# Kernel tuning notes

Hardware: AMD Instinct MI355X
Metric: run time of the kernel (lower is better)

The kernel has to match this reference:

```python
"""Hybrid decoder layer: macaron SwiGLU pair around a gated parallel token-mixing block.

One layer computes
  x <- x + 1/2 * SwiGLU_1(RMSNorm(x))
  h  = RMSNorm(x)
  one combined projection h @ w_in -> [stick-breaking q,k,v | dilated q,k,v | memory-attn q | 3 branch gates]
  A: stick-breaking attention (6 heads, strictly causal, no softmax, no positions)
  B: LongNet dilated sliding-window softmax attention (3 groups x 2 heads with (w,d) = (128,1),(512,4),(2048,16)),
     QK-norm + shared T5 relative bias; the groups are combined per position by their softmax denominators
  C: cross-attention into 256 memory tokens (4 heads, QK-norm)
  each branch -> D_MODEL, merged by per-channel sigmoid gates from h, then one output projection
  x <- x + merged @ w_out
  x <- x + 1/2 * SwiGLU_2(RMSNorm(x))
Inputs: x (BATCH, SEQ, D_MODEL), mem (BATCH, 256, D_MODEL), weights. Output: (BATCH, SEQ, D_MODEL).
"""
import math
import jax
import jax.numpy as jnp
from jax import lax
import numpy as np

D_MODEL = 1024
BATCH = 4
SEQ = 8192
DEPTH = 1

HEAD_DIM = 64
N_SB_HEADS = 6
DIL_GROUPS = ((128, 1), (512, 4), (2048, 16))
HG = 2
N_DIL_HEADS = HG * len(DIL_GROUPS)
N_X_HEADS = 4
N_MEM = 256
D_FF = 2816
N_BUCKETS = 32
MAX_DISTANCE = 2048
Q_BLOCK = 128
EPS = 1e-6
N_BRANCH = 3
SB_W = N_SB_HEADS * HEAD_DIM
DIL_W = N_DIL_HEADS * HEAD_DIM
DIL_OUT_W = HG * HEAD_DIM
X_W = N_X_HEADS * HEAD_DIM
IN_COLS = 3 * SB_W + 3 * DIL_W + X_W + N_BRANCH * D_MODEL


def _rmsnorm(x, g):
    xf = x.astype(jnp.float32)
    y = xf * lax.rsqrt(jnp.mean(xf * xf, axis=-1, keepdims=True) + EPS)
    return (y * g.astype(jnp.float32)).astype(x.dtype)


def _swiglu(h, w_gu, w_down):
    a, b = jnp.split(h @ w_gu, 2, axis=-1)
    return (jax.nn.silu(a) * b) @ w_down


def _t5_bucket(dist):
    max_exact = N_BUCKETS // 2
    nf = jnp.maximum(dist, 1).astype(jnp.float32)
    large = max_exact + (jnp.log(nf / max_exact) / math.log(MAX_DISTANCE / max_exact)
                         * (N_BUCKETS - max_exact)).astype(jnp.int32)
    large = jnp.minimum(large, N_BUCKETS - 1)
    return jnp.where(dist < max_exact, dist, large)


def _stick_breaking(q, k, v):
    B, S, H, Dh = q.shape
    scale = 1.0 / math.sqrt(Dh)
    s_pos = jnp.arange(S, dtype=jnp.int32)

    def block(t0):
        qb = lax.dynamic_slice_in_dim(q, t0, Q_BLOCK, axis=1)
        z = jnp.einsum('bqhd,bkhd->bhqk', qb, k).astype(jnp.float32) * scale
        t = t0 + jnp.arange(Q_BLOCK, dtype=jnp.int32)
        causal = (s_pos[None, :] < t[:, None])[None, None]
        log_beta = jax.nn.log_sigmoid(z)
        log_keep = jnp.where(causal, jax.nn.log_sigmoid(-z), 0.0)
        after = lax.cumsum(log_keep, axis=3, reverse=True) - log_keep
        a = jnp.where(causal, jnp.exp(log_beta + after), 0.0)
        return jnp.einsum('bhqk,bkhd->bqhd', a.astype(v.dtype), v)

    starts = jnp.arange(S // Q_BLOCK, dtype=jnp.int32) * Q_BLOCK
    o = lax.map(block, starts)
    return o.transpose(1, 0, 2, 3, 4).reshape(B, S, H * Dh)


def _dilated_attention(q, k, v, rel_bias):
    B, S, _, Dh = q.shape
    qs = [q[:, :, g * HG:(g + 1) * HG] for g in range(len(DIL_GROUPS))]
    ks = [k[:, :, g * HG:(g + 1) * HG] for g in range(len(DIL_GROUPS))]
    vs = [v[:, :, g * HG:(g + 1) * HG] for g in range(len(DIL_GROUPS))]
    dists, biases = [], []
    for g, (w, d) in enumerate(DIL_GROUPS):
        dist = d * jnp.arange(w // d + 1, dtype=jnp.int32)
        dists.append(dist)
        tbl = rel_bias[:, g * HG:(g + 1) * HG].astype(jnp.float32)
        biases.append(tbl[_t5_bucket(dist)].T)

    def block(t0):
        t = t0 + jnp.arange(Q_BLOCK, dtype=jnp.int32)
        outs, lses = [], []
        for g in range(len(DIL_GROUPS)):
            qb = lax.dynamic_slice_in_dim(qs[g], t0, Q_BLOCK, axis=1)
            idx = t[:, None] - dists[g][None, :]
            valid = idx >= 0
            idx = jnp.maximum(idx, 0)
            kg = ks[g][:, idx]
            vg = vs[g][:, idx]
            logits = jnp.einsum('bqhd,bqkhd->bhqk', qb, kg).astype(jnp.float32)
            logits = logits + biases[g][None, :, None, :]
            logits = jnp.where(valid[None, None], logits, -jnp.inf)
            lse = jax.nn.logsumexp(logits, axis=-1)
            p = jnp.exp(logits - lse[..., None])
            outs.append(jnp.einsum('bhqk,bqkhd->bqhd', p.astype(vg.dtype), vg).astype(jnp.float32))
            lses.append(lse)
        wts = jax.nn.softmax(jnp.stack(lses, axis=0), axis=0)
        wts = wts.transpose(0, 1, 3, 2)[..., None]
        o = jnp.sum(wts * jnp.stack(outs, axis=0), axis=0)
        return o.astype(q.dtype).reshape(B, Q_BLOCK, HG * Dh)

    starts = jnp.arange(S // Q_BLOCK, dtype=jnp.int32) * Q_BLOCK
    o = lax.map(block, starts)
    return o.transpose(1, 0, 2, 3).reshape(B, S, HG * Dh)


def _memory_attention(q, mk, mv):
    B, S, H, Dh = q.shape
    logits = jnp.einsum('bshd,bmhd->bhsm', q, mk).astype(jnp.float32)
    p = jax.nn.softmax(logits, axis=-1)
    o = jnp.einsum('bhsm,bmhd->bshd', p.astype(mv.dtype), mv)
    return o.reshape(B, S, H * Dh)


def setup_inputs(seed: int = 0) -> dict:
    key = jax.random.key(seed)
    ks = jax.random.split(key, 24)
    f32 = jnp.float32

    def w(k, shape, fan_in, mult=1.0):
        return jax.random.normal(k, shape, f32) * (mult * fan_in ** -0.5)

    def gain(k, shape):
        return 1.0 + 0.05 * jax.random.normal(k, shape, f32)

    return {
        "x": jax.random.normal(ks[0], (BATCH, SEQ, D_MODEL), f32),
        "mem": jax.random.normal(ks[1], (BATCH, N_MEM, D_MODEL), f32),
        "rel_bias": 0.2 * jax.random.normal(ks[2], (N_BUCKETS, N_DIL_HEADS), f32),
        "ffn1_norm": gain(ks[3], (DEPTH, D_MODEL)),
        "ffn1_w_gu": w(ks[4], (DEPTH, D_MODEL, 2 * D_FF), D_MODEL),
        "ffn1_w_down": w(ks[5], (DEPTH, D_FF, D_MODEL), D_FF),
        "mix_norm": gain(ks[6], (DEPTH, D_MODEL)),
        "mem_norm": gain(ks[7], (DEPTH, D_MODEL)),
        "w_in": w(ks[8], (DEPTH, D_MODEL, IN_COLS), D_MODEL),
        "w_mem_kv": w(ks[9], (DEPTH, D_MODEL, 2 * X_W), D_MODEL),
        "dil_q_gain": gain(ks[10], (DEPTH, HEAD_DIM)),
        "dil_k_gain": gain(ks[11], (DEPTH, HEAD_DIM)),
        "x_q_gain": gain(ks[12], (DEPTH, HEAD_DIM)),
        "x_k_gain": gain(ks[13], (DEPTH, HEAD_DIM)),
        "w_br_sb": w(ks[14], (DEPTH, SB_W, D_MODEL), SB_W),
        "w_br_dil": w(ks[15], (DEPTH, DIL_OUT_W, D_MODEL), DIL_OUT_W),
        "w_br_x": w(ks[16], (DEPTH, X_W, D_MODEL), X_W),
        "w_out": w(ks[17], (DEPTH, D_MODEL, D_MODEL), D_MODEL),
        "ffn2_norm": gain(ks[18], (DEPTH, D_MODEL)),
        "ffn2_w_gu": w(ks[19], (DEPTH, D_MODEL, 2 * D_FF), D_MODEL),
        "ffn2_w_down": w(ks[20], (DEPTH, D_FF, D_MODEL), D_FF),
    }


def reference(x, mem, rel_bias, ffn1_norm, ffn1_w_gu, ffn1_w_down, mix_norm, mem_norm, w_in,
              w_mem_kv, dil_q_gain, dil_k_gain, x_q_gain, x_k_gain, w_br_sb, w_br_dil, w_br_x,
              w_out, ffn2_norm, ffn2_w_gu, ffn2_w_down):
    B, S, D = x.shape
    M = mem.shape[1]
    scale = 1.0 / math.sqrt(HEAD_DIM)
    split_at = [int(i) for i in np.cumsum([SB_W, SB_W, SB_W, DIL_W, DIL_W, DIL_W, X_W])]
    for l in range(DEPTH):
        x = x + 0.5 * _swiglu(_rmsnorm(x, ffn1_norm[l]), ffn1_w_gu[l], ffn1_w_down[l])

        h = _rmsnorm(x, mix_norm[l])
        proj = h @ w_in[l]
        q_sb, k_sb, v_sb, q_d, k_d, v_d, q_x, gates = jnp.split(proj, split_at, axis=-1)

        o_sb = _stick_breaking(q_sb.reshape(B, S, N_SB_HEADS, HEAD_DIM),
                               k_sb.reshape(B, S, N_SB_HEADS, HEAD_DIM),
                               v_sb.reshape(B, S, N_SB_HEADS, HEAD_DIM))

        qd = _rmsnorm(q_d.reshape(B, S, N_DIL_HEADS, HEAD_DIM), dil_q_gain[l]) * scale
        kd = _rmsnorm(k_d.reshape(B, S, N_DIL_HEADS, HEAD_DIM), dil_k_gain[l])
        o_dil = _dilated_attention(qd, kd, v_d.reshape(B, S, N_DIL_HEADS, HEAD_DIM), rel_bias)

        mn = _rmsnorm(mem, mem_norm[l])
        mk, mv = jnp.split(mn @ w_mem_kv[l], 2, axis=-1)
        mk = _rmsnorm(mk.reshape(B, M, N_X_HEADS, HEAD_DIM), x_k_gain[l])
        mv = mv.reshape(B, M, N_X_HEADS, HEAD_DIM)
        qx = _rmsnorm(q_x.reshape(B, S, N_X_HEADS, HEAD_DIM), x_q_gain[l]) * scale
        o_x = _memory_attention(qx, mk, mv)

        g = jax.nn.sigmoid(gates.astype(jnp.float32)).reshape(B, S, N_BRANCH, D).astype(x.dtype)
        merged = (g[:, :, 0] * (o_sb @ w_br_sb[l])
                  + g[:, :, 1] * (o_dil @ w_br_dil[l])
                  + g[:, :, 2] * (o_x @ w_br_x[l]))
        x = x + merged @ w_out[l]

        x = x + 0.5 * _swiglu(_rmsnorm(x, ffn2_norm[l]), ffn2_w_gu[l], ffn2_w_down[l])
    return x
```

## Files before the change

### kernel.hip

```cpp
#include <hip/hip_runtime.h>
#include <cstdint>
#include <cstdio>

constexpr int NB = 4, S = 8192, D = 1024, M = NB * S;
constexpr int FF = 2816, NGU = 2 * FF;
constexpr int HD = 64;
constexpr int NQKV = 2560, NGATE = 3072, INCOLS = NQKV + NGATE;
constexpr int NMEM = 256, MROWS = NB * NMEM;
constexpr int NOC = 768;
constexpr float EPS = 1e-6f;
constexpr float LOG2E = 1.4426950408889634f;
constexpr float QSCALE = 0.125f * LOG2E;

typedef unsigned short bf16_t;
__device__ __forceinline__ float bf2f(bf16_t v) { return __uint_as_float(((unsigned)v) << 16); }
__device__ __forceinline__ bf16_t f2bf(float f) { unsigned u = __float_as_uint(f); return (bf16_t)((u + 0x7fffu + ((u >> 16) & 1u)) >> 16); }

constexpr size_t MiB = 1u << 20;
constexpr size_t WS_CTL = 0, CTL_ZERO_BYTES = 1 * MiB;
constexpr size_t WS_SS1 = 256 * 1024, WS_SS2 = 384 * 1024, WS_RSTD0 = 512 * 1024, WS_BIAS = 768 * 1024;
constexpr size_t WS_WGU1 = 2 * MiB, WS_WD1 = 13 * MiB, WS_WIN = 19 * MiB, WS_WGU2 = 30 * MiB, WS_WD2 = 41 * MiB, WS_WOUT = 47 * MiB, WS_WSB = 49 * MiB  , WS_WDIL = 51 * MiB, WS_WX = 52 * MiB, WS_WSB2 = 53 * MiB;
constexpr size_t WS_MK = 54 * MiB, WS_MVT = 55 * MiB;
constexpr size_t WS_XB = 64 * MiB;
constexpr size_t WS_BIG = 128 * MiB;
constexpr size_t WS_G = 288 * MiB;
constexpr size_t WS_END = 480 * MiB;
static_assert(WS_WGU1 + (size_t)NGU * D * 2 <= WS_WD1 && WS_WD1 + (size_t)D * FF * 2 <= WS_WIN && WS_WIN + (size_t)INCOLS * D * 2 <= WS_WGU2 && WS_WGU2 + (size_t)NGU * D * 2 <= WS_WD2 &&
              WS_WD2 + (size_t)D * FF * 2 <= WS_WOUT && WS_WOUT + (size_t)D * D * 2 <= WS_WSB && WS_XB + (size_t)M * D * 2 <= WS_BIG && WS_BIG + (size_t)M * NQKV * 2 <= WS_G && WS_G + (size_t)M * NGATE * 2 <= WS_END, "d_ws map");

__device__ const unsigned char T5B[3][129] = {
 {0,1,2,3,4,5,6,7,8,9,10,11,12,13,14,15,16,16,16,16,16,16,17,17,17,17,17,17,17,17,18,18,18,18,18,18,18,18,18,18,19,19,19,19,19,19,19,19,19,19,19,19,19,19,20,20,20,20,20,20,20,20,20,20,20,20,20,20,20,20,20,20,20,21,21,21,21,21,21,21,21,21,21,21,21,21,21,21,21,21,21,21,21,21,21,21,21,21,21,22,22,22,22,22,22,22,22,22,22,22,22,22,22,22,22,22,22,22,22,22,22,22,22,22,22,22,22,22,22},
 {0,4,8,12,16,16,17,17,18,18,19,19,19,19,20,20,20,20,20,21,21,21,21,21,21,22,22,22,22,22,22,22,22,22,23,23,23,23,23,23,23,23,23,23,23,23,24,24,24,24,24,24,24,24,24,24,24,24,24,24,24,24,25,25,25,25,25,25,25,25,25,25,25,25,25,25,25,25,25,25,25,25,25,26,26,26,26,26,26,26,26,26,26,26,26,26,26,26,26,26,26,26,26,26,26,26,26,26,26,26,26,26,26,27,27,27,27,27,27,27,27,27,27,27,27,27,27,27,27},
 {0,16,18,19,20,21,21,22,22,23,23,23,24,24,24,24,25,25,25,25,25,26,26,26,26,26,26,26,26,27,27,27,27,27,27,27,27,27,27,28,28,28,28,28,28,28,28,28,28,28,28,28,29,29,29,29,29,29,29,29,29,29,29,29,29,29,29,29,29,29,30,30,30,30,30,30,30,30,30,30,30,30,30,30,30,30,30,30,30,30,30,30,30,30,30,31,31,31,31,31,31,31,31,31,31,31,31,31,31,31,31,31,31,31,31,31,31,31,31,31,31,31,31,31,31,31,31,31,31}};

struct Ptrs {
    const float *x, *mem, *rel_bias, *ffn1_norm, *ffn1_w_gu, *ffn1_w_down, *mix_norm, *mem_norm, *w_in, *w_mem_kv,
                *dil_q_gain, *dil_k_gain, *x_q_gain, *x_k_gain, *w_br_sb, *w_br_dil, *w_br_x, *w_out, *ffn2_norm, *ffn2_w_gu, *ffn2_w_down;
    float* out; unsigned char* ws;
};

namespace nv {
__global__ void __launch_bounds__(256) rowprep(const float* x, bf16_t* XB, float* RSTD) {
    const int row = blockIdx.x * 4 + (threadIdx.x >> 6), lane = threadIdx.x & 63;
    const float* xr = x + (size_t)row * D; float s = 0.f;
    for (int c = lane; c < D; c += 64) { const float v = xr[c]; s += v * v; XB[(size_t)row * D + c] = f2bf(v); }
    for (int o = 1; o < 64; o <<= 1) s += __shfl_xor(s, o);
    if (lane == 0) RSTD[row] = 1.0f / sqrtf(s * (1.0f / D) + EPS);
}
__global__ void bias_tab(const float* rel_bias, float* BIAS) {
    const int i = threadIdx.x; if (i >= 129) return;
    for (int g = 0; g < 3; ++g) for (int hh = 0; hh < 2; ++hh) BIAS[(g * 2 + hh) * 129 + i] = rel_bias[T5B[g][i] * 6 + g * 2 + hh] * LOG2E;
}
__device__ __forceinline__ void tile_mm(float (&acc)[4][4], const bf16_t* A, int lda, const float* W, int ldw, int wcol, const float* gain, int K, int row0, float* sA, float* sB) {
    const int tid = threadIdx.x, ty = tid >> 4, tx = tid & 15;
    for (int k0 = 0; k0 < K; k0 += 16) {
        { const int r = tid >> 2, kk = (tid & 3) * 4; const bf16_t* ap = A + (size_t)(row0 + r) * lda + k0 + kk;
          for (int i = 0; i < 4; ++i) sA[(kk + i) * 65 + r] = bf2f(ap[i]); }
        { const int k = tid >> 4, n = (tid & 15) * 4; const float g = gain ? gain[k0 + k] : 1.0f; const float* wp = W + (size_t)(k0 + k) * ldw + wcol + n;
          for (int j = 0; j < 4; ++j) sB[k * 64 + n + j] = wp[j] * g; }
        __syncthreads();
#pragma unroll
        for (int k = 0; k < 16; ++k) { float a[4], b[4];
#pragma unroll
            for (int i = 0; i < 4; ++i) a[i] = sA[k * 65 + ty * 4 + i];
#pragma unroll
            for (int j = 0; j < 4; ++j) b[j] = sB[k * 64 + tx * 4 + j];
#pragma unroll
            for (int i = 0; i < 4; ++i)
#pragma unroll
                for (int j = 0; j < 4; ++j) acc[i][j] += a[i] * b[j]; }
        __syncthreads();
    }
}
#define NV_TILE_DECL __shared__ float sA[16 * 65]; __shared__ float sB[16 * 64]; const int tid = threadIdx.x, ty = tid >> 4, tx = tid & 15; const int row0 = blockIdx.y * 64, col0 = blockIdx.x * 64;
#define NV_ZERO(a) for (int i = 0; i < 4; ++i) for (int j = 0; j < 4; ++j) a[i][j] = 0.f;

__global__ void __launch_bounds__(256) ffn_up(const bf16_t* A, const float* W, const float* gain, const float* RSTD, const float* SS, bf16_t* H) {
    NV_TILE_DECL; float a[4][4], b[4][4]; NV_ZERO(a); NV_ZERO(b);
    tile_mm(a, A, D, W, NGU, col0, gain, D, row0, sA, sB);
    tile_mm(b, A, D, W, NGU, FF + col0, gain, D, row0, sA, sB);
    for (int i = 0; i < 4; ++i) { const int row = row0 + ty * 4 + i; const float r = RSTD ? RSTD[row] : 1.0f / sqrtf(SS[row] * (1.0f / D) + EPS);
        for (int j = 0; j < 4; ++j) { const float av = a[i][j] * r, bv = b[i][j] * r; const float h = av / (1.0f + __expf(-av)) * bv; H[(size_t)row * FF + col0 + tx * 4 + j] = f2bf(h); } }
}
__global__ void __launch_bounds__(256) gemm_res(const bf16_t* A, int lda, int K, const float* W, const float* res, float alpha, float* out, bf16_t* XB, float* SS) {
    NV_TILE_DECL; float a[4][4]; NV_ZERO(a);
    tile_mm(a, A, lda, W, D, col0, nullptr, K, row0, sA, sB);
    for (int i = 0; i < 4; ++i) { const int row = row0 + ty * 4 + i; float s = 0.f;
        for (int j = 0; j < 4; ++j) { const size_t o = (size_t)row * D + col0 + tx * 4 + j; const float v = res[o] + alpha * a[i][j]; out[o] = v; if (XB) XB[o] = f2bf(v); s += v * v; }
        if (SS) { s += __shfl_xor(s, 1); s += __shfl_xor(s, 2); s += __shfl_xor(s, 4); s += __shfl_xor(s, 8); if (tx == 0) atomicAdd(SS + row, s); } }
}
__global__ void __launch_bounds__(256) win(const bf16_t* A, const float* W, const float* gain, const float* SS, const float* gq, const float* gk, const float* gxq, bf16_t* QKV, bf16_t* G) {
    NV_TILE_DECL; float a[4][4]; NV_ZERO(a);
    tile_mm(a, A, D, W, INCOLS, col0, gain, D, row0, sA, sB);
    const int head = col0 / 64;
    for (int i = 0; i < 4; ++i) { const int row = row0 + ty * 4 + i; const float r = 1.0f / sqrtf(SS[row] * (1.0f / D) + EPS); float s = 0.f;
        for (int j = 0; j < 4; ++j) { a[i][j] *= r; s += a[i][j] * a[i][j]; }
        s += __shfl_xor(s, 1); s += __shfl_xor(s, 2); s += __shfl_xor(s, 4); s += __shfl_xor(s, 8);
        const float hr = 1.0f / sqrtf(s * (1.0f / HD) + EPS);
        for (int j = 0; j < 4; ++j) { const int d = tx * 4 + j; float v = a[i][j];
            if (head >= 40) { G[(size_t)row * NGATE + (col0 - NQKV) + d] = f2bf(1.0f / (1.0f + __expf(-v))); continue; }
            if (head < 6) v *= QSCALE;
            else if (head >= 18 && head < 24) v = v * hr * gq[d] * QSCALE;
            else if (head >= 24 && head < 30) v = v * hr * gk[d];
            else if (head >= 36) v = v * hr * gxq[d] * QSCALE;
            QKV[(size_t)row * NQKV + col0 + d] = f2bf(v); } }
}
__global__ void __launch_bounds__(512) memkv(const float* mem, const float* gmem, const float* W, const float* gxk, bf16_t* MK, bf16_t* MVT) {
    __shared__ float sx[D]; __shared__ float red[8];
    const int row = blockIdx.x, tid = threadIdx.x, lane = tid & 63, w = tid >> 6; float s = 0.f;
    for (int c = tid; c < D; c += 512) { const float v = mem[(size_t)row * D + c]; s += v * v; sx[c] = v * gmem[c]; }
    for (int o = 1; o < 64; o <<= 1) s += __shfl_xor(s, o);
    if (lane == 0) red[w] = s; __syncthreads();
    float tot = 0.f; for (int i = 0; i < 8; ++i) tot += red[i];
    const float r = 1.0f / sqrtf(tot * (1.0f / D) + EPS);
    float acc = 0.f; for (int k = 0; k < D; ++k) acc += sx[k] * W[(size_t)k * 512 + tid];
    acc *= r;
    const int b = row / NMEM, m = row % NMEM, head = w & 3, d = lane;
    if (w < 4) { float q = acc * acc; for (int o = 1; o < 64; o <<= 1) q += __shfl_xor(q, o);
        MK[(size_t)row * 256 + head * 64 + d] = f2bf(acc / sqrtf(q * (1.0f / HD) + EPS) * gxk[d]); }
    else MVT[((size_t)(b * 4 + head) * 64 + d) * NMEM + m] = f2bf(acc);
}
__device__ __forceinline__ void load_row64(float (&v)[64], const bf16_t* p) {
    const uint4* p4 = (const uint4*)p;
#pragma unroll
    for (int i = 0; i < 8; ++i) { const uint4 u = p4[i]; const unsigned w[4] = {u.x, u.y, u.z, u.w};
#pragma unroll
        for (int j = 0; j < 4; ++j) { v[i * 8 + j * 2] = __uint_as_float(w[j] << 16); v[i * 8 + j * 2 + 1] = __uint_as_float(w[j] & 0xffff0000u); } }
}
__global__ void __launch_bounds__(64) sb_attn(const bf16_t* QKV, bf16_t* OC) {
    const int t = blockIdx.x * 64 + threadIdx.x, h = blockIdx.y, b = blockIdx.z;
    float q[64], o[64]; load_row64(q, QKV + (size_t)(b * S + t) * NQKV + h * 64);
#pragma unroll
    for (int d = 0; d < 64; ++d) o[d] = 0.f;
    float after = 0.f;
    for (int s = blockIdx.x * 64 + 62; s >= 0; --s) {
        const bf16_t* kp = QKV + (size_t)(b * S + s) * NQKV + 384 + h * 64; const bf16_t* vp = kp + 384;
        float kv[64]; load_row64(kv, kp); float z = 0.f;
#pragma unroll
        for (int d = 0; d < 64; ++d) z += q[d] * kv[d];
        const float e = exp2f(-fabsf(z)), l2 = log2f(1.0f + e), sp = fmaxf(z, 0.f) + l2, lb = z - sp;
        const bool on = s < t; const float a = on ? exp2f(lb + after) : 0.f; if (on) after -= sp;
        load_row64(kv, vp);
#pragma unroll
        for (int d = 0; d < 64; ++d) o[d] += a * kv[d];
    }
    bf16_t* op = OC + (size_t)(b * S + t) * NOC + h * 64;
#pragma unroll
    for (int d = 0; d < 64; ++d) op[d] = f2bf(o[d]);
}
__global__ void __launch_bounds__(64) dil_attn(const bf16_t* QKV, const float* BIAS, bf16_t* OC) {
    const int t = blockIdx.x * 64 + threadIdx.x, hh = blockIdx.y, b = blockIdx.z;
    float o[64];
#pragma unroll
    for (int d = 0; d < 64; ++d) o[d] = 0.f;
    float mx = -1e30f, Z = 0.f;
    for (int g = 0; g < 3; ++g) { const int dl = g == 0 ? 1 : (g == 1 ? 4 : 16); const int head = g * 2 + hh;
        float q[64]; load_row64(q, QKV + (size_t)(b * S + t) * NQKV + 1152 + head * 64);
        for (int i = 0; i <= 128; ++i) { const int pos = t - dl * i; if (pos < 0) break;
            const bf16_t* kp = QKV + (size_t)(b * S + pos) * NQKV + 1536 + head * 64; float kv[64]; load_row64(kv, kp); float z = 0.f;
#pragma unroll
            for (int d = 0; d < 64; ++d) z += q[d] * kv[d];
            z += BIAS[(g * 2 + hh) * 129 + i];
            const float mn = fmaxf(mx, z), al = exp2f(mx - mn), p = exp2f(z - mn); mx = mn; Z = Z * al + p;
            load_row64(kv, kp + 384);
#pragma unroll
            for (int d = 0; d < 64; ++d) o[d] = o[d] * al + p * kv[d]; } }
    const float rz = 1.0f / Z; bf16_t* op = OC + (size_t)(b * S + t) * NOC + 384 + hh * 64;
#pragma unroll
    for (int d = 0; d < 64; ++d) op[d] = f2bf(o[d] * rz);
}
__global__ void __launch_bounds__(64) mem_attn(const bf16_t* QKV, const bf16_t* MK, const bf16_t* MVT, bf16_t* OC) {
    const int t = blockIdx.x * 64 + threadIdx.x, head = blockIdx.y, b = blockIdx.z;
    float q[64], o[64]; load_row64(q, QKV + (size_t)(b * S + t) * NQKV + 2304 + head * 64);
#pragma unroll
    for (int d = 0; d < 64; ++d) o[d] = 0.f;
    float mx = -1e30f, Z = 0.f;
    for (int m = 0; m < NMEM; ++m) { float kv[64]; load_row64(kv, MK + (size_t)(b * NMEM + m) * 256 + head * 64); float z = 0.f;
#pragma unroll
        for (int d = 0; d < 64; ++d) z += q[d] * kv[d];
        const float mn = fmaxf(mx, z), al = exp2f(mx - mn), p = exp2f(z - mn); mx = mn; Z = Z * al + p;
#pragma unroll
        for (int d = 0; d < 64; ++d) o[d] = o[d] * al + p * bf2f(MVT[((size_t)(b * 4 + head) * 64 + d) * NMEM + m]); }
    const float rz = 1.0f / Z; bf16_t* op = OC + (size_t)(b * S + t) * NOC + 512 + head * 64;
#pragma unroll
    for (int d = 0; d < 64; ++d) op[d] = f2bf(o[d] * rz);
}
__global__ void __launch_bounds__(256) merge(const bf16_t* OC, const float* Wsb, const float* Wdil, const float* Wx, bf16_t* G) {
    NV_TILE_DECL; float a0[4][4], a1[4][4], a2[4][4]; NV_ZERO(a0); NV_ZERO(a1); NV_ZERO(a2);
    tile_mm(a0, OC, NOC, Wsb, D, col0, nullptr, 384, row0, sA, sB);
    tile_mm(a1, OC + 384, NOC, Wdil, D, col0, nullptr, 128, row0, sA, sB);
    tile_mm(a2, OC + 512, NOC, Wx, D, col0, nullptr, 256, row0, sA, sB);
    for (int i = 0; i < 4; ++i) { const int row = row0 + ty * 4 + i;
        for (int j = 0; j < 4; ++j) { bf16_t* gp = G + (size_t)row * NGATE + col0 + tx * 4 + j;
            const float v = bf2f(gp[0]) * a0[i][j] + bf2f(gp[D]) * a1[i][j] + bf2f(gp[2 * D]) * a2[i][j]; gp[0] = f2bf(v); } }
}
}

namespace pg8 {
#define PG8_LAS __attribute__((address_space(3)))
typedef short bf16x8 __attribute__((ext_vector_type(8)));
typedef float f32x4 __attribute__((ext_vector_type(4)));
typedef float f32x2 __attribute__((ext_vector_type(2)));
typedef unsigned u32x4 __attribute__((ext_vector_type(4)));
typedef unsigned u32x2 __attribute__((ext_vector_type(2)));
constexpr int BM = 256, BK = 64, HALF = 128, HTB = HALF * BK * 2  , STAGE_BYTES = 8 * HTB, NXCD = 8, WGM = 8;

__host__ __device__ __forceinline__ int lds_byte(int r, int c) { const int st = (r >> 4) * 2 + (c >> 5), rr = r & 15, cc = c & 31, ob = rr * 64 + cc * 2; return st * 1024 + (ob ^ (((ob >> 9) & 1) << 5)); }
__host__ __device__ __forceinline__ void stage_rc(int b, int& R, int& C) { const int st = b / 1024, sb = b % 1024, swz = sb ^ (((sb >> 9) & 1) << 5); R = (st >> 1) * 16 + swz / 64; C = (st & 1) * 32 + (swz % 64) / 2; }
__host__ __device__ __forceinline__ int perm32(int rho) { const int n = rho >> 4, i = rho & 15; return 8 * (i >> 2) + 4 * n + (i & 3); }

struct Unit { int pm, pn; };
struct Gemm { const bf16_t* A; const bf16_t* Bt; int M, N, K, lda; };

struct StaticOrder {
    int nM, nN, nwg, G, c;
    __host__ __device__ void init(int M_, int N_, int G_, int c_) { nM = M_ / BM; nN = N_ / BM; nwg = nM * nN; G = G_; c = c_; }
    __host__ __device__ bool next(int i, Unit& u) const {
        const long L = (long)i * G + c; if (L >= nwg) return false;
        int wgid = (int)L; { const int q = nwg / NXCD, r = nwg % NXCD, xcd = wgid % NXCD, off = wgid / NXCD; wgid = (xcd < r ? xcd * (q + 1) : r * (q + 1) + (xcd - r) * q) + off; }
        const int nig = WGM * nN, gid = wgid / nig, fm = gid * WGM, gsz = (nM - fm) < WGM ? (nM - fm) : WGM;
        u.pm = fm + ((wgid % nig) % gsz); u.pn = (wgid % nig) / gsz; return true;
    }
};

typedef float f32x2_t __attribute__((ext_vector_type(2))); typedef __bf16 bf16x2_t __attribute__((ext_vector_type(2)));
__device__ __forceinline__ unsigned cvt_pk_bf16(float lo, float hi) { const f32x2_t v = {lo, hi}; return __builtin_bit_cast(unsigned, __builtin_convertvector(v, bf16x2_t)); }
__device__ __forceinline__ float fast_sigmoid(float v) { return __builtin_amdgcn_rcpf(1.0f + __builtin_amdgcn_exp2f(-LOG2E * v)); }
__device__ __forceinline__ float row_rstd(const float* rstd, const float* ss, int row) { return rstd ? rstd[row] : __builtin_amdgcn_rsqf(ss[row] * (1.0f / D) + EPS); }

struct EpiFfnUp {
    static constexpr bool PERM = true, FOLD = false, EPI_TWICE = false, EPI_DRY = false;
    bf16_t* H; const float* rstd; const float* ss;
    __device__ __forceinline__ void operator()(const f32x4 (&acc)[2][2][4][2], const Unit& u, int wr, int wc, int fr, int fq) const {
        const int row0 = u.pm * BM + wr * 64 + fr, col0 = u.pn * 128 + wc * 32 + 8 * fq;
#pragma unroll
        for (int ai = 0; ai < 2; ++ai)
#pragma unroll
            for (int m = 0; m < 4; ++m) { const int row = row0 + ai * HALF + m * 16; const float r = row_rstd(rstd, ss, row); float h[8];
#pragma unroll
                for (int n = 0; n < 2; ++n)
#pragma unroll
                    for (int i = 0; i < 4; ++i) { const float a = acc[ai][0][m][n][i] * r, b = acc[ai][1][m][n][i] * r; h[n * 4 + i] = a * fast_sigmoid(a) * b; }
                u32x4 w; w.x = cvt_pk_bf16(h[0], h[1]); w.y = cvt_pk_bf16(h[2], h[3]); w.z = cvt_pk_bf16(h[4], h[5]); w.w = cvt_pk_bf16(h[6], h[7]);
                *(u32x4*)(H + (size_t)row * FF + col0) = w; }
    }
};
template <bool RES_BF16, bool OUT_F32, bool OUT_BF16> struct EpiRes {
    static constexpr bool PERM = false, FOLD = false, EPI_TWICE = false, EPI_DRY = false;
    const float* resf; const bf16_t* resb; float* out; bf16_t* xb; float* ss; float alpha;
    __device__ __forceinline__ void operator()(const f32x4 (&acc)[2][2][4][2], const Unit& u, int wr, int wc, int fr, int fq) const {
        const int row0 = u.pm * BM + wr * 64 + fr, col0 = u.pn * BM + wc * 32 + 4 * fq;
#pragma unroll
        for (int ai = 0; ai < 2; ++ai)
#pragma unroll
            for (int m = 0; m < 4; ++m) { const int row = row0 + ai * HALF + m * 16; const size_t off = (size_t)row * D + col0; float s = 0.f; f32x4 rv[2][2];
#pragma unroll
                for (int bj = 0; bj < 2; ++bj)
#pragma unroll
                    for (int n = 0; n < 2; ++n) {
                        if (RES_BF16) { const u32x2 w = *(const u32x2*)(resb + off + bj * HALF + n * 16);
                            rv[bj][n] = (f32x4){__uint_as_float(w.x << 16), __uint_as_float(w.x & 0xffff0000u), __uint_as_float(w.y << 16), __uint_as_float(w.y & 0xffff0000u)}; }
                        else rv[bj][n] = *(const f32x4*)(resf + off + bj * HALF + n * 16); }
#pragma unroll
                for (int bj = 0; bj < 2; ++bj)
#pragma unroll
                    for (int n = 0; n < 2; ++n) { const f32x4 o = rv[bj][n] + acc[ai][bj][m][n] * alpha;
                        if (OUT_F32) *(f32x4*)(out + off + bj * HALF + n * 16) = o;
                        s += (o[0] * o[0] + o[1] * o[1]) + (o[2] * o[2] + o[3] * o[3]);
                        if (OUT_BF16) { u32x2 w; w.x = cvt_pk_bf16(o[0], o[1]); w.y = cvt_pk_bf16(o[2], o[3]); *(u32x2*)(xb + off + bj * HALF + n * 16) = w; } }
                if (ss) { s += __shfl_xor(s, 16); s += __shfl_xor(s, 32); if (fq == 0) atomicAdd(ss + row, s); }
                asm volatile("" ::: "memory"); }
    }
};
struct EpiWin {
    static constexpr bool PERM = true, FOLD = false, EPI_TWICE = false, EPI_DRY = false;
    bf16_t* QKV; bf16_t* G; const float* ss1; const float *gq, *gk, *gxq; bf16_t* dry; bf16_t* drybase;
    __device__ __forceinline__ void operator()(const f32x4 (&acc)[2][2][4][2], const Unit& u, int wr, int wc, int fr, int fq) const {
        const int row0 = u.pm * BM + wr * 64 + fr;
        if (u.pn >= 10) {
            const int col0 = (u.pn - 10) * BM + wc * 64 + 8 * fq;
#pragma unroll
            for (int ai = 0; ai < 2; ++ai)
#pragma unroll
                for (int m = 0; m < 4; ++m) { const int row = row0 + ai * HALF + m * 16; const float r = row_rstd(nullptr, ss1, row);
#pragma unroll
                    for (int bj = 0; bj < 2; ++bj) { const f32x4 v0 = acc[ai][bj][m][0] * r, v1 = acc[ai][bj][m][1] * r; u32x4 w;
                        w.x = cvt_pk_bf16(fast_sigmoid(v0[0]), fast_sigmoid(v0[1])); w.y = cvt_pk_bf16(fast_sigmoid(v0[2]), fast_sigmoid(v0[3]));
                        w.z = cvt_pk_bf16(fast_sigmoid(v1[0]), fast_sigmoid(v1[1])); w.w = cvt_pk_bf16(fast_sigmoid(v1[2]), fast_sigmoid(v1[3]));
                        *(u32x4*)(dry ? dry + ((fr + 16 * fq) * 8) : G + (size_t)row * NGATE + col0 + bj * 32) = w; } }
            return;
        }
        const int head = 4 * u.pn + wc;
        const bool norm = (head >= 18 && head < 30) || head >= 36;
        const float* gain = (head >= 18 && head < 24) ? gq : (head >= 24 && head < 30) ? gk : (head >= 36) ? gxq : nullptr;
        const float cs = (head < 6 || (head >= 18 && head < 24) || head >= 36) ? QSCALE : 1.0f;
        f32x4 mul[2][2];
#pragma unroll
        for (int bj = 0; bj < 2; ++bj)
#pragma unroll
            for (int n = 0; n < 2; ++n) { f32x4 g = {1.f, 1.f, 1.f, 1.f}; if (gain) g = *(const f32x4*)(gain + 32 * bj + 8 * fq + 4 * n); mul[bj][n] = g * cs; }
#pragma unroll
        for (int ai = 0; ai < 2; ++ai)
#pragma unroll
            for (int m = 0; m < 4; ++m) { const int row = row0 + ai * HALF + m * 16; const float r = row_rstd(nullptr, ss1, row); f32x4 v[2][2]; float s = 0.f;
#pragma unroll
                for (int bj = 0; bj < 2; ++bj)
#pragma unroll
                    for (int n = 0; n < 2; ++n) { v[bj][n] = acc[ai][bj][m][n] * r; const f32x4 t = v[bj][n]; s += (t[0] * t[0] + t[1] * t[1]) + (t[2] * t[2] + t[3] * t[3]); }
                float hr = 1.0f;
                if (norm) { s += __shfl_xor(s, 16); s += __shfl_xor(s, 32); hr = __builtin_amdgcn_rsqf(s * (1.0f / HD) + EPS); }
#pragma unroll
                for (int bj = 0; bj < 2; ++bj) { const f32x4 v0 = v[bj][0] * mul[bj][0] * hr, v1 = v[bj][1] * mul[bj][1] * hr; u32x4 w;
                    w.x = cvt_pk_bf16(v0[0], v0[1]); w.y = cvt_pk_bf16(v0[2], v0[3]); w.z = cvt_pk_bf16(v1[0], v1[1]); w.w = cvt_pk_bf16(v1[2], v1[3]);
                    *(u32x4*)(dry ? dry + ((fr + 16 * fq) * 8) : QKV + (size_t)row * NQKV + head * 64 + bj * 32 + 8 * fq) = w; } }
    }
};
template <int STEP> struct EpiBranch {
    static constexpr bool PERM = false, FOLD = false, EPI_TWICE = false, EPI_DRY = false;
    bf16_t* G; bf16_t* macc;
    static __device__ __forceinline__ f32x4 up4(u32x2 w) { return (f32x4){__uint_as_float(w.x << 16), __uint_as_float(w.x & 0xffff0000u), __uint_as_float(w.y << 16), __uint_as_float(w.y & 0xffff0000u)}; }
    __device__ __forceinline__ void operator()(const f32x4 (&acc)[2][2][4][2], const Unit& u, int wr, int wc, int fr, int fq) const {
        const int row0 = u.pm * BM + wr * 64 + fr, col0 = u.pn * BM + wc * 32 + 4 * fq;
#pragma unroll
        for (int ai = 0; ai < 2; ++ai)
#pragma unroll
            for (int m = 0; m < 4; ++m) { const int row = row0 + ai * HALF + m * 16;
#pragma unroll
                for (int bj = 0; bj < 2; ++bj)
#pragma unroll
                    for (int n = 0; n < 2; ++n) { const int col = col0 + bj * HALF + n * 16; bf16_t* gp = G + (size_t)row * NGATE + col; bf16_t* mp = macc + (size_t)row * D + col;
                        f32x4 v = up4(*(const u32x2*)(gp + STEP * D)) * acc[ai][bj][m][n];
                        if (STEP > 0) v += up4(*(const u32x2*)mp);
                        u32x2 w; w.x = cvt_pk_bf16(v[0], v[1]); w.y = cvt_pk_bf16(v[2], v[3]);
                        if (STEP < 2) *(u32x2*)mp = w; else *(u32x2*)gp = w; }
                asm volatile("" ::: "memory"); }
    }
};
struct EpiMerge {
    static constexpr bool PERM = false, FOLD = true, EPI_TWICE = false, EPI_DRY = false;
    static constexpr int F1 = 6, F2 = 8, NT = 12;
    bf16_t* G;
    static __device__ __forceinline__ f32x4 ldg(const bf16_t* p) { const u32x2 w = *(const u32x2*)p;
        f32x4 g = {__uint_as_float(w.x << 16), __uint_as_float(w.x & 0xffff0000u), __uint_as_float(w.y << 16), __uint_as_float(w.y & 0xffff0000u)};
#pragma unroll
        for (int i = 0; i < 4; ++i) g[i] = fmaxf(g[i], 1e-20f);
        return g; }
    __device__ __forceinline__ void fold(f32x4 (&acc)[2][2][4][2], const Unit& u, int step, int wr, int wc, int fr, int fq) const {
        int ln; asm volatile("v_mbcnt_lo_u32_b32 %0, -1, 0\n\tv_mbcnt_hi_u32_b32 %0, -1, %0" : "=v"(ln));
        const int row0 = u.pm * BM + wr * 64 + (ln & 15), col0 = u.pn * BM + wc * 32 + 4 * (ln >> 4);
#pragma unroll
        for (int ai = 0; ai < 2; ++ai)
#pragma unroll
            for (int m = 0; m < 4; ++m) { const bf16_t* gp = G + (unsigned)((row0 + ai * HALF + m * 16) * NGATE + col0 + step * D);
#pragma unroll
                for (int bj = 0; bj < 2; ++bj)
#pragma unroll
                    for (int n = 0; n < 2; ++n) { const f32x4 ga = ldg(gp + bj * HALF + n * 16), gb = ldg(gp + D + bj * HALF + n * 16); f32x4 r;
#pragma unroll
                        for (int i = 0; i < 4; ++i) r[i] = ga[i] * __builtin_amdgcn_rcpf(gb[i]);
                        acc[ai][bj][m][n] *= r; }
                asm volatile("" ::: "memory"); }
    }
    __device__ __forceinline__ void operator()(const f32x4 (&acc)[2][2][4][2], const Unit& u, int wr, int wc, int fr, int fq) const {
        int ln; asm volatile("v_mbcnt_lo_u32_b32 %0, -1, 0\n\tv_mbcnt_hi_u32_b32 %0, -1, %0" : "=v"(ln));
        const int row0 = u.pm * BM + wr * 64 + (ln & 15), col0 = u.pn * BM + wc * 32 + 4 * (ln >> 4);
#pragma unroll
        for (int ai = 0; ai < 2; ++ai)
#pragma unroll
            for (int m = 0; m < 4; ++m) { bf16_t* gp = G + (unsigned)((row0 + ai * HALF + m * 16) * NGATE + col0);
#pragma unroll
                for (int bj = 0; bj < 2; ++bj)
#pragma unroll
                    for (int n = 0; n < 2; ++n) { const f32x4 v = acc[ai][bj][m][n] * ldg(gp + 2 * D + bj * HALF + n * 16);
                        u32x2 w; w.x = cvt_pk_bf16(v[0], v[1]); w.y = cvt_pk_bf16(v[2], v[3]); *(u32x2*)(gp + bj * HALF + n * 16) = w; }
                asm volatile("" ::: "memory"); }
    }
};

template <class Epi, class Sched>
__device__ __forceinline__ void gemm_phase(PG8_LAS unsigned char* lds, const Gemm g, const Sched& S, const Epi& E, const int wid  ) {
    int lane; asm volatile("v_mbcnt_lo_u32_b32 %0, -1, 0\n\tv_mbcnt_hi_u32_b32 %0, -1, %0" : "=v"(lane));
    const int tid = wid * 64 + lane, wr = wid >> 2, wc = wid & 3, fr = lane & 15, fq = lane >> 4;
    const int K = g.K, nt = K / BK, lda = g.lda;
    unsigned voffA[2], voffB[2];
#pragma unroll
    for (int i = 0; i < 2; ++i) { int R, C; stage_rc(tid * 16 + i * 8192, R, C); const int Rb = Epi::PERM ? ((R & ~31) + perm32(R & 31)) : R;
        voffA[i] = (unsigned)(R * lda + C) * 2u; voffB[i] = (unsigned)(Rb * K + C) * 2u; }
    const size_t kstep = (size_t)(BK * 2);
    const size_t hsA = (size_t)HALF * lda * 2, hsB = (size_t)HALF * K * 2;
    const size_t tsA = 2 * hsA, tsB = 2 * hsB;
    const unsigned ldsw = (unsigned)wid * 1024u;
    const int aoff = lds_byte(wr * 64 + fr, fq * 8), boff = lds_byte(wc * 32 + fr, fq * 8);
#define PG8_SA(b, h) (((b) * 2 + (h)) * HTB)
#define PG8_SB(b, h) ((4 + (b) * 2 + (h)) * HTB)
#define PG8_STAGE(bufoff, gbase, voff) do { _Pragma("unroll") for (int _i = 0; _i < 2; ++_i) \
        __builtin_amdgcn_global_load_lds((const unsigned*)((const char*)(gbase) + (voff)[_i]), (PG8_LAS unsigned*)(lds + (bufoff) + ldsw + _i * 8192), 16, 0, 0); } while (0)
    PG8_LAS const unsigned char* ldsA = lds + aoff; PG8_LAS const unsigned char* ldsB = lds + 4 * HTB + boff;
    asm volatile("" : "+v"(ldsA), "+v"(ldsB));
#define PG8_LDA(dst, b, h) do { _Pragma("unroll") for (int m = 0; m < 4; ++m) _Pragma("unroll") for (int k = 0; k < 2; ++k) dst[m][k] = *(const PG8_LAS bf16x8*)(ldsA + ((b) * 2 + (h)) * HTB + m * 2048 + k * 1024); } while (0)
#define PG8_LDB(dst, b, h) do { _Pragma("unroll") for (int n = 0; n < 2; ++n) _Pragma("unroll") for (int k = 0; k < 2; ++k) dst[n][k] = *(const PG8_LAS bf16x8*)(ldsB + ((b) * 2 + (h)) * HTB + n * 2048 + k * 1024); } while (0)
#define PG8_MMA(ai, bj, At, Bt) do { __builtin_amdgcn_s_setprio(1); _Pragma("unroll") for (int m = 0; m < 4; ++m) _Pragma("unroll") for (int n = 0; n < 2; ++n) _Pragma("unroll") for (int k = 0; k < 2; ++k) \
        acc[ai][bj][m][n] = __builtin_amdgcn_mfma_f32_16x16x32_bf16(Bt[n][k], At[m][k], acc[ai][bj][m][n], 0, 0, 0); __builtin_amdgcn_s_setprio(0); } while (0)
#define PG8_WAIT_V(n) asm volatile("s_waitcnt vmcnt(" #n ")" ::: "memory")
#define PG8_WAIT_L(n) asm volatile("s_waitcnt lgkmcnt(" #n ")" ::: "memory")
#define PG8_BAR __builtin_amdgcn_s_barrier()
#define PG8_SCHED __builtin_amdgcn_sched_barrier(0)
#define PG8_KTILE2(t) do { \
            const bool last = (t == nt - 2); \
            const char* a1 = cA + (size_t)(t + 1) * kstep; \
            const char* a2 = last ? nA : cA + (size_t)(t + 2) * kstep; const char* b2 = last ? nB : cB + (size_t)(t + 2) * kstep; \
            const char* a3 = a2 + kstep; const char* b3 = b2 + kstep; \
            PG8_LDB(B0, 0, 0); PG8_LDB(B1, 0, 1); PG8_SCHED; PG8_LDA(At, 0, 0); PG8_STAGE(PG8_SA(1, 1), a1 + hsA, voffA); \
            PG8_WAIT_V(8); PG8_WAIT_L(0); PG8_BAR; PG8_MMA(0, 0, At, B0); PG8_MMA(0, 1, At, B1); PG8_BAR; PG8_SCHED; \
            PG8_LDA(At, 0, 1); PG8_STAGE(PG8_SB(0, 0), b2, voffB); PG8_STAGE(PG8_SB(0, 1), b2 + hsB, voffB); PG8_STAGE(PG8_SA(0, 0), a2, voffA); \
            PG8_WAIT_V(8); PG8_WAIT_L(0); PG8_BAR; PG8_MMA(1, 0, At, B0); PG8_MMA(1, 1, At, B1); PG8_BAR; PG8_SCHED; \
            PG8_LDB(B0, 1, 0); PG8_LDB(B1, 1, 1); PG8_SCHED; PG8_LDA(At, 1, 0); PG8_STAGE(PG8_SA(0, 1), a2 + hsA, voffA); \
            PG8_WAIT_V(8); PG8_WAIT_L(0); PG8_BAR; PG8_MMA(0, 0, At, B0); PG8_MMA(0, 1, At, B1); PG8_BAR; PG8_SCHED; \
            PG8_LDA(At, 1, 1); PG8_STAGE(PG8_SB(1, 0), b3, voffB); PG8_STAGE(PG8_SB(1, 1), b3 + hsB, voffB); PG8_STAGE(PG8_SA(1, 0), a3, voffA); \
            PG8_WAIT_V(8); PG8_WAIT_L(0); PG8_BAR; PG8_MMA(1, 0, At, B0); PG8_MMA(1, 1, At, B1); PG8_BAR; PG8_SCHED; \
        } while (0)
    Unit cur, nxt; int ui = 0;
    if (!S.next(0, cur)) return;
    f32x4 acc[2][2][4][2];
#pragma unroll
    for (int a = 0; a < 2; ++a)
#pragma unroll
        for (int b = 0; b < 2; ++b)
#pragma unroll
            for (int m = 0; m < 4; ++m)
#pragma unroll
                for (int n = 0; n < 2; ++n) acc[a][b][m][n] = (f32x4){0.f, 0.f, 0.f, 0.f};
    bf16x8 At[4][2], B0[2][2], B1[2][2];
    const char* cA = (const char*)g.A + (size_t)cur.pm * tsA; const char* cB = (const char*)g.Bt + (size_t)cur.pn * tsB;
    PG8_STAGE(PG8_SB(0, 0), cB, voffB); PG8_STAGE(PG8_SB(0, 1), cB + hsB, voffB); PG8_STAGE(PG8_SA(0, 0), cA, voffA); PG8_STAGE(PG8_SA(0, 1), cA + hsA, voffA);
    if (wr == 1) PG8_BAR;
    PG8_WAIT_V(2); PG8_BAR;
    PG8_STAGE(PG8_SB(1, 0), cB + kstep, voffB); PG8_STAGE(PG8_SA(1, 0), cA + kstep, voffA); PG8_STAGE(PG8_SB(1, 1), cB + hsB + kstep, voffB);
    PG8_WAIT_V(6); PG8_BAR;
    for (;;) {
        const bool has_next = S.next(ui + 1, nxt);
        const char* nA = has_next ? (const char*)g.A + (size_t)nxt.pm * tsA : cA; const char* nB = has_next ? (const char*)g.Bt + (size_t)nxt.pn * tsB : cB;
        if constexpr (Epi::FOLD) {
            static_assert(Epi::NT == 12 && Epi::F1 == 6 && Epi::F2 == 8, "the fold walk below is written out for K = 384 | 128 | 256");
            PG8_KTILE2(0); PG8_KTILE2(2); PG8_KTILE2(4);
            PG8_SCHED; E.fold(acc, cur, 0, wr, wc, fr, fq); PG8_SCHED;
            PG8_KTILE2(6);
            PG8_SCHED; E.fold(acc, cur, 1, wr, wc, fr, fq); PG8_SCHED;
            PG8_KTILE2(8); PG8_KTILE2(10);
        } else {
            for (int t = 0; t < nt; t += 2) PG8_KTILE2(t);
        }
        if (wr == 0) PG8_BAR;
        E(acc, cur, wr, wc, fr, fq);
        if constexpr (Epi::EPI_TWICE) { asm volatile("" ::: "memory"); E(acc, cur, wr, wc, fr, fq); }
        if constexpr (Epi::EPI_DRY) { asm volatile("" ::: "memory"); Epi E2 = E; E2.dry = E.drybase + (size_t)(blockIdx.x * 8 + wid) * 512; E2(acc, cur, wr, wc, fr, fq); }
        if (!has_next) break;
#pragma unroll
        for (int a = 0; a < 2; ++a)
#pragma unroll
            for (int b = 0; b < 2; ++b)
#pragma unroll
                for (int m = 0; m < 4; ++m)
#pragma unroll
                    for (int n = 0; n < 2; ++n) acc[a][b][m][n] = (f32x4){0.f, 0.f, 0.f, 0.f};
        cur = nxt; cA = nA; cB = nB; ++ui;
        if (wr == 1) PG8_BAR;
    }
    PG8_WAIT_V(0);
    PG8_BAR;
#undef PG8_SA
#undef PG8_SB
#undef PG8_STAGE
#undef PG8_LDA
#undef PG8_LDB
#undef PG8_MMA
#undef PG8_WAIT_V
#undef PG8_WAIT_L
#undef PG8_BAR
#undef PG8_SCHED
#undef PG8_KTILE2
}
}

namespace att {
#define ATT_LAS __attribute__((address_space(3)))
typedef short bf16x8 __attribute__((ext_vector_type(8)));
typedef short s16x4 __attribute__((ext_vector_type(4)));
typedef float f32x16 __attribute__((ext_vector_type(16)));
typedef unsigned u32x2 __attribute__((ext_vector_type(2)));
typedef unsigned u32x4 __attribute__((ext_vector_type(4)));
constexpr int KSTRIDE = 144, KSTAGE = 32 * KSTRIDE;
constexpr int VSTRIDE = 192, VSTAGE = 32 * VSTRIDE;
constexpr int WSTAGE = KSTAGE + VSTAGE;
constexpr int TBLN = 132;
constexpr int LDS_TBL = 0, LDS_VST = 4096, LDS_BYTES = LDS_VST + 8 * WSTAGE;
constexpr float NEG = -1e30f;
__device__ __forceinline__ int crow(int r, int hi) { return (r & 3) + 8 * (r >> 2) + 4 * hi; }
typedef float f32x2_t __attribute__((ext_vector_type(2))); typedef __bf16 bf16x2_t __attribute__((ext_vector_type(2)));
__device__ __forceinline__ unsigned cvtpk(float lo, float hi) { const f32x2_t v = {lo, hi}; return __builtin_bit_cast(unsigned, __builtin_convertvector(v, bf16x2_t)); }

__device__ __forceinline__ void load_frag4(bf16x8 (&f)[4], const bf16_t* rowp, int hi) {
#pragma unroll
    for (int d0 = 0; d0 < 4; ++d0) f[d0] = *(const bf16x8*)(rowp + d0 * 16 + hi * 8);
}
__device__ __forceinline__ f32x16 qk_tile(const bf16x8 (&kf)[4], const bf16x8 (&qf)[4]) {
    f32x16 s = {0.f, 0.f, 0.f, 0.f, 0.f, 0.f, 0.f, 0.f, 0.f, 0.f, 0.f, 0.f, 0.f, 0.f, 0.f, 0.f};
#pragma unroll
    for (int d0 = 0; d0 < 4; ++d0) s = __builtin_amdgcn_mfma_f32_32x32x16_bf16(kf[d0], qf[d0], s, 0, 0, 0);
    return s;
}
struct TileRegs { u32x4 k[4], v[4]; };
template <class KRow, class VRow> __device__ __forceinline__ void load_tile(TileRegs& t, KRow krow, VRow vrow, int lane) {
#pragma unroll
    for (int j = 0; j < 4; ++j) { const int r = 8 * j + (lane >> 3); t.k[j] = *(const u32x4*)(krow(r) + (lane & 7) * 8); t.v[j] = *(const u32x4*)(vrow(r) + (lane & 7) * 8); }
}
__device__ __forceinline__ void stage_tile(ATT_LAS unsigned char* st, const TileRegs& t, int lane) {
#pragma unroll
    for (int j = 0; j < 4; ++j) { const int r = 8 * j + (lane >> 3);
        *(ATT_LAS u32x4*)(st + r * KSTRIDE + (lane & 7) * 16) = t.k[j]; *(ATT_LAS u32x4*)(st + KSTAGE + r * VSTRIDE + (lane & 7) * 16) = t.v[j]; }
}
__device__ __forceinline__ void read_kfrag(bf16x8 (&kf)[4], ATT_LAS const unsigned char* st, int lane) {
    ATT_LAS const unsigned char* p = st + (lane & 31) * KSTRIDE + (lane >> 5) * 16;
#pragma unroll
    for (int d0 = 0; d0 < 4; ++d0) kf[d0] = *(ATT_LAS const bf16x8*)(p + d0 * 32);
}
typedef short v4i16_t __attribute__((ext_vector_type(4)));
__device__ __forceinline__ s16x4 vtr(ATT_LAS const unsigned char* p) { return __builtin_bit_cast(s16x4, __builtin_amdgcn_ds_read_tr16_b64_v4i16((ATT_LAS v4i16_t*)p)); }
__device__ __forceinline__ void pv_lds(f32x16 (&o)[2], ATT_LAS const unsigned char* vb, const bf16x8 (&pw)[2]) {
#pragma unroll
    for (int s = 0; s < 2; ++s)
#pragma unroll
        for (int d0 = 0; d0 < 2; ++d0) { const s16x4 lo = vtr(vb + (16 * s) * VSTRIDE + 64 * d0), hi = vtr(vb + (16 * s + 8) * VSTRIDE + 64 * d0);
            const bf16x8 vf = {lo[0], lo[1], lo[2], lo[3], hi[0], hi[1], hi[2], hi[3]};
            o[d0] = __builtin_amdgcn_mfma_f32_32x32x16_bf16(vf, pw[s], o[d0], 0, 0, 0); }
}
__device__ __forceinline__ void pack_p(bf16x8 (&pw)[2], const f32x16& p) {
#pragma unroll
    for (int s = 0; s < 2; ++s) { u32x4 w; w.x = cvtpk(p[8 * s], p[8 * s + 1]); w.y = cvtpk(p[8 * s + 2], p[8 * s + 3]); w.z = cvtpk(p[8 * s + 4], p[8 * s + 5]); w.w = cvtpk(p[8 * s + 6], p[8 * s + 7]);
        pw[s] = __builtin_bit_cast(bf16x8, w); }
}
__device__ __forceinline__ void softmax_step(f32x16& p, float& m, float& zl, f32x16 (&o)[2]) {
    float tm = fmaxf(fmaxf(p[0], p[1]), fmaxf(p[2], p[3]));
#pragma unroll
    for (int r = 4; r < 16; r += 4) tm = fmaxf(tm, fmaxf(fmaxf(p[r], p[r + 1]), fmaxf(p[r + 2], p[r + 3])));
    tm = fmaxf(tm, __shfl_xor(tm, 32));
    const float mn = fmaxf(m, tm), al = __builtin_amdgcn_exp2f(m - mn); m = mn;
    float s = 0.f;
#pragma unroll
    for (int r = 0; r < 16; ++r) { p[r] = __builtin_amdgcn_exp2f(p[r] - mn); s += p[r]; }
    zl = zl * al + s;
#pragma unroll
    for (int d0 = 0; d0 < 2; ++d0)
#pragma unroll
        for (int r = 0; r < 16; ++r) o[d0][r] *= al;
}
__device__ __forceinline__ void store_o(const f32x16 (&o)[2], float scale, bf16_t* orow, int hi) {
#pragma unroll
    for (int d0 = 0; d0 < 2; ++d0)
#pragma unroll
        for (int g = 0; g < 4; ++g) { u32x2 w; w.x = cvtpk(o[d0][4 * g] * scale, o[d0][4 * g + 1] * scale); w.y = cvtpk(o[d0][4 * g + 2] * scale, o[d0][4 * g + 3] * scale);
            *(u32x2*)(orow + 32 * d0 + 8 * g + 4 * hi) = w; }
}

__device__ __forceinline__ void sb_unit(int id, const bf16_t* QKV, bf16_t* OC, ATT_LAS unsigned char* vst, int lane) {
    const int bh = id >> 8, qt = id & 255, b = bh / 6, h = bh - 6 * b, t0 = qt * 32, i = lane & 31, hi = lane >> 5;
    const bf16_t* base = QKV + (size_t)b * S * NQKV + h * 64;
    bf16x8 qf[4]; load_frag4(qf, base + (size_t)(t0 + i) * NQKV, hi);
    f32x16 o[2];
#pragma unroll
    for (int r = 0; r < 16; ++r) { o[0][r] = 0.f; o[1][r] = 0.f; }
    ATT_LAS const unsigned char* vb = vst + KSTAGE + (4 * hi + ((lane & 15) >> 2)) * VSTRIDE + ((lane >> 4) & 1) * 32 + (lane & 3) * 8;
    float c = 0.f;
    TileRegs tn;
    load_tile(tn, [&](int r) { return base + 384 + (size_t)(t0 + r) * NQKV; }, [&](int r) { return base + 768 + (size_t)(t0 + r) * NQKV; }, lane);
#pragma unroll 1
    for (int k0 = t0; ; k0 -= 32) {
        const TileRegs tc = tn;
        const bool more = k0 >= 32;
        if (more) { const int kn = k0 - 32; load_tile(tn, [&](int r) { return base + 384 + (size_t)(kn + r) * NQKV; }, [&](int r) { return base + 768 + (size_t)(kn + r) * NQKV; }, lane); }
        asm volatile("s_waitcnt lgkmcnt(0)" ::: "memory");
        stage_tile(vst, tc, lane);
        asm volatile("s_waitcnt lgkmcnt(0)" ::: "memory");
        bf16x8 kf[4]; read_kfrag(kf, vst, lane);
        f32x16 z = qk_tile(kf, qf);
        float w[16];
        const bool diag = (k0 == t0);
#pragma unroll
        for (int r = 0; r < 16; ++r) { const float zz = z[r], e = __builtin_amdgcn_exp2f(-fabsf(zz)), l2 = __builtin_amdgcn_logf(1.0f + e);
            float sp = fmaxf(zz, 0.f) + l2, lb = fminf(zz, 0.f) - l2;
            if (diag && !(crow(r, hi) < i)) { sp = 0.f; lb = NEG; }
            w[r] = sp; z[r] = lb; }
        float a[16], T[4], Tp[4];
#pragma unroll
        for (int g = 0; g < 4; ++g) { a[4 * g + 3] = 0.f; a[4 * g + 2] = w[4 * g + 3]; a[4 * g + 1] = a[4 * g + 2] + w[4 * g + 2]; a[4 * g] = a[4 * g + 1] + w[4 * g + 1]; T[g] = a[4 * g] + w[4 * g]; }
#pragma unroll
        for (int g = 0; g < 4; ++g) Tp[g] = __shfl_xor(T[g], 32);
        const float p3 = T[3] + Tp[3], p2 = T[2] + Tp[2], p1 = T[1] + Tp[1], p0 = T[0] + Tp[0];
        float cum[4]; cum[3] = 0.f; cum[2] = p3; cum[1] = p3 + p2; cum[0] = cum[1] + p1; const float total = cum[0] + p0;
        f32x16 p;
#pragma unroll
        for (int g = 0; g < 4; ++g) { const float bg = c - cum[g] - (hi == 0 ? Tp[g] : 0.f);
#pragma unroll
            for (int j = 0; j < 4; ++j) p[4 * g + j] = __builtin_amdgcn_exp2f(z[4 * g + j] + (bg - a[4 * g + j])); }
        c -= total;
        bf16x8 pw[2]; pack_p(pw, p);
        asm volatile("s_waitcnt lgkmcnt(0)" ::: "memory");
        pv_lds(o, vb, pw);
        if (!more || __all(c < -150.0f)) break;
    }
    store_o(o, 1.0f, OC + (size_t)(b * S + t0 + i) * NOC + h * 64, hi);
}

__device__ __forceinline__ void dil_tile(int T, int& g, int& kt) { if (T < 5) { g = 2; kt = T; } else if (T < 13) { g = 1; kt = T - 5; } else { g = 0; kt = T - 13; } }
__device__ __forceinline__ void dil_unit(int id, const bf16_t* QKV, bf16_t* OC, ATT_LAS const float* tbl, ATT_LAS unsigned char* vst, int lane) {
    const int b = id >> 9, hh = (id >> 8) & 1, blk = (id >> 4) & 15, res = id & 15, i = lane & 31, hi = lane >> 5;
    const int tb = 512 * blk + res, tq = tb + 16 * i;
    const bf16_t* base = QKV + (size_t)b * S * NQKV;
    f32x16 o[2];
#pragma unroll
    for (int r = 0; r < 16; ++r) { o[0][r] = 0.f; o[1][r] = 0.f; }
    ATT_LAS const unsigned char* vb = vst + KSTAGE + (4 * hi + ((lane & 15) >> 2)) * VSTRIDE + ((lane >> 4) & 1) * 32 + (lane & 3) * 8;
    float m = NEG, zl = 0.f;
    bf16x8 qf[4]; TileRegs tn;
#define DIL_LOAD(T_) do { int g_, kt_; dil_tile((T_), g_, kt_); const int sh_ = 2 * g_, hd_ = 2 * g_ + hh, rg_ = tb & ((1 << sh_) - 1), Jt_ = (tb >> sh_) - 128 + 32 * kt_, Jm_ = (S >> sh_) - 1; \
        auto krow_ = [&](int r) { int J_ = Jt_ + r; J_ = J_ < 0 ? 0 : J_; J_ = J_ > Jm_ ? Jm_ : J_; return base + (size_t)(rg_ + (J_ << sh_)) * NQKV + 1536 + hd_ * 64; }; \
        load_tile(tn, krow_, [&](int r) { return krow_(r) + 384; }, lane); } while (0)
    DIL_LOAD(0);
    int gprev = -1;
#pragma unroll 1
    for (int T = 0; T < 33; ++T) {
        int g, kt; dil_tile(T, g, kt);
        const int sh = 2 * g, sq = 16 >> sh, Jt0 = (tb >> sh) - 128 + 32 * kt;
        if (g != gprev) { load_frag4(qf, base + (size_t)tq * NQKV + 1152 + (2 * g + hh) * 64, hi); gprev = g; }
        const TileRegs tc = tn;
        if (T + 1 < 33) DIL_LOAD(T + 1);
        if (Jt0 + 31 < 0) continue;
        ATT_LAS const float* tb_g = tbl + (g * 2 + hh) * TBLN + 1;
        asm volatile("s_waitcnt lgkmcnt(0)" ::: "memory");
        stage_tile(vst, tc, lane);
        asm volatile("s_waitcnt lgkmcnt(0)" ::: "memory");
        bf16x8 kf[4]; read_kfrag(kf, vst, lane);
        f32x16 p = qk_tile(kf, qf);
        const int c0 = sq * i + 128 - 32 * kt - 4 * hi;
#pragma unroll
        for (int r = 0; r < 16; ++r) { const int kk = (r & 3) + 8 * (r >> 2); int idx = c0 - kk; idx = idx < -1 ? -1 : idx; idx = idx > 129 ? 129 : idx;
            float bv = tb_g[idx]; if (Jt0 + 4 * hi + kk < 0) bv = NEG; p[r] += bv; }
        softmax_step(p, m, zl, o);
        bf16x8 pw[2]; pack_p(pw, p);
        asm volatile("s_waitcnt lgkmcnt(0)" ::: "memory");
        pv_lds(o, vb, pw);
    }
#undef DIL_LOAD
    const float Z = zl + __shfl_xor(zl, 32);
    store_o(o, 1.0f / Z, OC + (size_t)(b * S + tq) * NOC + 384 + hh * 64, hi);
}

__device__ __forceinline__ void mem_unit(int id, const bf16_t* QKV, const bf16_t* MK, const bf16_t* MV, bf16_t* OC, ATT_LAS unsigned char* vst, int lane) {
    const int b = id >> 10, head = (id >> 8) & 3, qt = id & 255, t0 = qt * 32, i = lane & 31, hi = lane >> 5;
    bf16x8 qf[4]; load_frag4(qf, QKV + (size_t)(b * S + t0 + i) * NQKV + 2304 + head * 64, hi);
    f32x16 o[2];
#pragma unroll
    for (int r = 0; r < 16; ++r) { o[0][r] = 0.f; o[1][r] = 0.f; }
    ATT_LAS const unsigned char* vb = vst + KSTAGE + (4 * hi + ((lane & 15) >> 2)) * VSTRIDE + ((lane >> 4) & 1) * 32 + (lane & 3) * 8;
    float m = NEG, zl = 0.f;
    const bf16_t* kb = MK + (size_t)(b * NMEM) * 256 + head * 64; const bf16_t* vbs = MV + (size_t)(b * NMEM) * 256 + head * 64;
    TileRegs tn;
    load_tile(tn, [&](int r) { return kb + (size_t)r * 256; }, [&](int r) { return vbs + (size_t)r * 256; }, lane);
#pragma unroll 1
    for (int kt = 0; kt < 8; ++kt) {
        const TileRegs tc = tn;
        if (kt + 1 < 8) { const int mn = 32 * (kt + 1); load_tile(tn, [&](int r) { return kb + (size_t)(mn + r) * 256; }, [&](int r) { return vbs + (size_t)(mn + r) * 256; }, lane); }
        asm volatile("s_waitcnt lgkmcnt(0)" ::: "memory");
        stage_tile(vst, tc, lane);
        asm volatile("s_waitcnt lgkmcnt(0)" ::: "memory");
        bf16x8 kf[4]; read_kfrag(kf, vst, lane);
        f32x16 p = qk_tile(kf, qf);
        softmax_step(p, m, zl, o);
        bf16x8 pw[2]; pack_p(pw, p);
        pv_lds(o, vb, pw);
    }
    const float Z = zl + __shfl_xor(zl, 32);
    store_o(o, 1.0f / Z, OC + (size_t)(b * S + t0 + i) * NOC + 512 + head * 64, hi);
}
}

constexpr int RING_OFF = 0, RING_BYTES = 131072;
constexpr int LDSCTL_OFF = RING_BYTES, MISC_OFF = LDSCTL_OFF + 320;
constexpr int LDS_BYTES = 147456;
static_assert(att::LDS_BYTES <= RING_BYTES && pg8::STAGE_BYTES <= RING_BYTES && MISC_OFF + 128 <= LDS_BYTES, "LDS map");
#define GAS __attribute__((address_space(1)))
#define LAS __attribute__((address_space(3)))
typedef unsigned v4u __attribute__((ext_vector_type(4)));
typedef float f32x4 __attribute__((ext_vector_type(4)));
typedef GAS unsigned gu32;
#define LDS_WAIT() asm volatile("s_waitcnt lgkmcnt(0)" ::: "memory")
constexpr int CW_BAR = 4096;
#define XB_TMO      128
#define XB_XCNT(j)  (256  + 64 * (j))
#define XB_XSUB(j)  (1280 + 64 * (j))
#define XB_XGEN(j)  (2304 + 64 * (j))
#define XB_TOP      3328
#define XB_TOPGEN   3392
#define XCD_BAR_WORDS 3456
#define XB_SPIN_CAP (1u << 18)

__device__ __forceinline__ unsigned xb_ld(unsigned* p)              { return __hip_atomic_load(p, __ATOMIC_RELAXED, __HIP_MEMORY_SCOPE_AGENT); }
__device__ __forceinline__ unsigned xb_add(unsigned* p, unsigned v) { return __hip_atomic_fetch_add(p, v, __ATOMIC_RELAXED, __HIP_MEMORY_SCOPE_AGENT); }
__device__ __forceinline__ unsigned xb_xcc_id() { return (unsigned)__builtin_amdgcn_s_getreg((3 << 11) | 20) & 0xFu; }
#define XB_SPIN(cond, bar) do { unsigned _sp = 0; while (cond) { __builtin_amdgcn_s_sleep(1); \
    if ((++_sp & 255u) == 0u) { if (xb_ld(&(bar)[XB_TMO])) break; if (_sp > XB_SPIN_CAP) { atomicAdd(&(bar)[XB_TMO], 1u); break; } } } } while (0)

struct XcdBarrier {
    int wave; unsigned* bar; unsigned x;
    volatile LAS unsigned* st;
};

__device__ __forceinline__ bool xb_thread0(int wave) { int ln; asm volatile("v_mbcnt_lo_u32_b32 %0, -1, 0\n\tv_mbcnt_hi_u32_b32 %0, -1, %0" : "=v"(ln)); return ln == 0 && wave == 0; }
__device__ __forceinline__ XcdBarrier xcd_barrier_post(unsigned* bar, volatile LAS unsigned* st, int wave) {
    XcdBarrier b; b.wave = wave; b.bar = bar; b.x = xb_xcc_id(); b.st = st;
    if (xb_thread0(wave)) (void)xb_add(&bar[XB_XCNT(b.x)], 1u);
    return b;
}
__device__ __forceinline__ void xcd_barrier_complete(unsigned* bar, unsigned x, unsigned& nloc, unsigned& nx) {
    const unsigned G = gridDim.x * gridDim.y * gridDim.z;
    unsigned sum, cnt, mine, sp = 0u;
    for (;;) {
        sum = 0u; cnt = 0u; mine = 0u;
#pragma unroll
        for (unsigned j = 0; j < 16; ++j) { const unsigned c = xb_ld(&bar[XB_XCNT(j)]); sum += c; cnt += (c > 0u) ? 1u : 0u; mine = (j == x) ? c : mine; }
        if (sum == G) break;
        __builtin_amdgcn_s_sleep(1);
        if ((++sp & 255u) == 0u) { if (xb_ld(&bar[XB_TMO])) break; if (sp > XB_SPIN_CAP) { atomicAdd(&bar[XB_TMO], 1u); break; } }
    }
    nloc = mine > 0u ? mine : 1u; nx = cnt > 0u ? cnt : 1u;
}

__device__ __forceinline__ void xcd_barrier(const XcdBarrier& b) {
    asm volatile("s_waitcnt vmcnt(0)" ::: "memory");
    __syncthreads();
    if (xb_thread0(b.wave)) {
        unsigned* bar = b.bar;
        __builtin_amdgcn_s_waitcnt(0);
        unsigned nloc = b.st[0], nx = b.st[1];
        if (nloc == 0u) { xcd_barrier_complete(bar, b.x, nloc, nx); b.st[0] = nloc; b.st[1] = nx; }
        const unsigned old = xb_add(&bar[XB_XSUB(b.x)], 1u);
        const unsigned gen = old / nloc;
        if (old + 1u == (gen + 1u) * nloc) {
            __builtin_amdgcn_fence(__ATOMIC_RELEASE, "agent");
            asm volatile("s_waitcnt vmcnt(0)" ::: "memory");
            const unsigned og = xb_add(&bar[XB_TOP], 1u);
            const unsigned tg = og / nx;
            if (og + 1u == (tg + 1u) * nx) xb_add(&bar[XB_TOPGEN], 1u);
            else XB_SPIN(xb_ld(&bar[XB_TOPGEN]) == tg, bar);
            __builtin_amdgcn_fence(__ATOMIC_ACQUIRE, "agent");
            xb_add(&bar[XB_XGEN(b.x)], 1u);
            asm volatile("s_waitcnt vmcnt(0)" ::: "memory");
        } else {
            XB_SPIN(xb_ld(&bar[XB_XGEN(b.x)]) == gen, bar);
            __builtin_amdgcn_fence(__ATOMIC_ACQUIRE, "agent");
            asm volatile("s_waitcnt vmcnt(0)" ::: "memory");
        }
    }
    __syncthreads();

}

struct Frame {
    LAS unsigned char* lds;
    volatile LAS unsigned* MISC;
    gu32* ctl;
    int wave, vcu, G;
};
__device__ __forceinline__ int lane_now() { int ln; asm volatile("v_mbcnt_lo_u32_b32 %0, -1, 0\n\tv_mbcnt_hi_u32_b32 %0, -1, %0" : "=v"(ln)); return ln; }

__device__ __forceinline__ unsigned pk2(float lo, float hi) { return (unsigned)f2bf(lo) | ((unsigned)f2bf(hi) << 16); }
__device__ __forceinline__ int dest_row(int kind, int n0) {
    if (kind == 1) return n0 < FF ? (n0 >> 7) * 256 + (n0 & 127) : ((n0 - FF) >> 7) * 256 + 128 + ((n0 - FF) & 127);
    if (kind == 2) return (n0 & ~255) + (((n0 >> 5) & 1) << 7) + (((n0 >> 6) & 3) << 5);
    return n0;
}
__device__ __forceinline__ void p0_transpose_item(const float* W, const float* gain, int K, int N, bf16_t* WT, int kind, int ldk, int koff, LAS float* scr, int item, int lane) {
    const int nblk = N / 32, kb = item / nblk, nb = item % nblk, k0 = 64 * kb, n0 = 32 * nb;
#pragma unroll
    for (int i = 0; i < 32; ++i) { const int kk = 2 * i + (lane >> 5); const float g = gain ? gain[k0 + kk] : 1.0f; scr[kk * 33 + (lane & 31)] = W[(size_t)(k0 + kk) * N + n0 + (lane & 31)] * g; }
    LDS_WAIT(); asm volatile("" ::: "memory");
    const int c = lane & 7, r0 = dest_row(kind, n0);
#pragma unroll
    for (int j = 0; j < 4; ++j) { const int n = (lane >> 3) + 8 * j; const LAS float* s = scr + (8 * c) * 33 + n;
        v4u o; o.x = pk2(s[0 * 33], s[1 * 33]); o.y = pk2(s[2 * 33], s[3 * 33]); o.z = pk2(s[4 * 33], s[5 * 33]); o.w = pk2(s[6 * 33], s[7 * 33]);
        *(GAS v4u*)(WT + (size_t)(r0 + n) * ldk + koff + k0 + 8 * c) = o; }
    LDS_WAIT(); asm volatile("" ::: "memory");
}
__device__ __forceinline__ float wave_sum(float v) {
#pragma unroll
    for (int o = 1; o < 64; o <<= 1) v += __shfl_xor(v, o);
    return v;
}
__device__ __forceinline__ void p0_row(const float* xrow, bf16_t* orow, float* rstd, int lane) {
    const GAS f32x4* xr = (const GAS f32x4*)xrow + lane;
    f32x4 v[4]; float s = 0.f;
#pragma unroll
    for (int j = 0; j < 4; ++j) { v[j] = xr[64 * j]; s += (v[j].x * v[j].x + v[j].y * v[j].y) + (v[j].z * v[j].z + v[j].w * v[j].w); }
    s = wave_sum(s);
    GAS unsigned long long* o8 = (GAS unsigned long long*)orow + lane;
#pragma unroll
    for (int j = 0; j < 4; ++j) o8[64 * j] = (unsigned long long)pk2(v[j].x, v[j].y) | ((unsigned long long)pk2(v[j].z, v[j].w) << 32);
    if (lane == 0) *rstd = 1.0f / sqrtf(s * (1.0f / D) + EPS);
}
#ifndef USE_FOLD
#define USE_FOLD 0
#endif
#ifndef P5_REP
#define P5_REP 0
#endif
#ifndef P0_REP_T
#define P0_REP_T 0
#endif
#ifndef P0_REP_R
#define P0_REP_R 0
#endif
struct WItem { const float* W; const float* gain; bf16_t* WT; int K, N, kind, ldk, koff; };
__device__ __forceinline__ void p0_prologue(Frame& F, const Ptrs& P) {
    unsigned char* ws = P.ws; const int lane_ = lane_now(), tid_ = F.wave * 64 + lane_;
    for (int u = F.vcu; u < 256; u += F.G) {
        const int rg = u >> 3, hd = u & 7, head = hd & 3, r0 = rg * 32, kb = 128 * F.wave;
        LAS float* sx = (LAS float*)(F.lds + F.wave * 16384);
        LAS float* part = (LAS float*)(F.lds + F.wave * 16384);
        const f32x4 gn = ((const GAS f32x4*)(P.mem_norm + kb))[lane_ & 31];
        float sq[16];
#pragma unroll
        for (int j = 0; j < 16; ++j) { const int r = 2 * j + (lane_ >> 5); const f32x4 v = ((const GAS f32x4*)(P.mem + (size_t)(r0 + r) * D + kb))[lane_ & 31];
            sq[j] = (v.x * v.x + v.y * v.y) + (v.z * v.z + v.w * v.w); *(LAS f32x4*)(sx + r * 128 + 4 * (lane_ & 31)) = v * gn; }
#pragma unroll
        for (int j = 0; j < 16; ++j) { float s = sq[j]; s += __shfl_xor(s, 1); s += __shfl_xor(s, 2); s += __shfl_xor(s, 4); s += __shfl_xor(s, 8); s += __shfl_xor(s, 16); sq[j] = s; }
        LDS_WAIT(); asm volatile("" ::: "memory");
        float av[32];
#pragma unroll
        for (int r = 0; r < 32; ++r) av[r] = 0.f;
        const float* wp = P.w_mem_kv + (size_t)kb * 512 + hd * 64 + lane_;
#pragma unroll 4
        for (int k = 0; k < 128; k += 4) { float w[4];
#pragma unroll
            for (int i = 0; i < 4; ++i) w[i] = wp[(size_t)(k + i) * 512];
#pragma unroll
            for (int r = 0; r < 32; ++r) { const f32x4 a = *(const LAS f32x4*)(sx + r * 128 + k); av[r] += (a.x * w[0] + a.y * w[1]) + (a.z * w[2] + a.w * w[3]); } }
        LDS_WAIT(); asm volatile("" ::: "memory");
#pragma unroll
        for (int r = 0; r < 32; ++r) part[r * 64 + lane_] = av[r];
#pragma unroll
        for (int j = 0; j < 16; ++j) if ((lane_ & 31) == 0) part[2048 + 2 * j + (lane_ >> 5)] = sq[j];
        __syncthreads();
        float fv[4], rs[4];
#pragma unroll
        for (int r = 0; r < 4; ++r) { const int row = 4 * F.wave + r; float s = 0.f, q = 0.f;
#pragma unroll
            for (int w8 = 0; w8 < 8; ++w8) { const LAS float* pp = (const LAS float*)(F.lds + w8 * 16384); s += pp[row * 64 + lane_]; q += pp[2048 + row]; }
            rs[r] = 1.0f / sqrtf(q * (1.0f / D) + EPS); fv[r] = s * rs[r]; }
        const int row0 = r0 + 4 * F.wave, b = row0 / NMEM, mi = row0 % NMEM;
        if (hd < 4) {
#pragma unroll
            for (int r = 0; r < 4; ++r) { const float q = wave_sum(fv[r] * fv[r]); ((bf16_t*)(ws + WS_MK))[(size_t)(row0 + r) * 256 + head * 64 + lane_] = f2bf(fv[r] / sqrtf(q * (1.0f / HD) + EPS) * P.x_k_gain[lane_]); }
        } else {
#pragma unroll
            for (int r = 0; r < 4; ++r) ((bf16_t*)(ws + WS_MVT))[(size_t)(row0 + r) * 256 + head * 64 + lane_] = f2bf(fv[r]);
        }
        __syncthreads();
    }
    if (F.vcu == 0 && tid_ < 129) { float* BIAS = (float*)(ws + WS_BIAS);
        for (int g = 0; g < 3; ++g) for (int hh = 0; hh < 2; ++hh) BIAS[(g * 2 + hh) * 129 + tid_] = P.rel_bias[T5B[g][tid_] * 6 + g * 2 + hh] * LOG2E; }
    LAS float* scr = (LAS float*)(F.lds + F.wave * 16384);
    const int gw = F.vcu * 8 + F.wave, NGW = F.G * 8;
    const WItem items[9] = {
        {P.ffn1_w_gu, P.ffn1_norm, (bf16_t*)(ws + WS_WGU1), D, NGU, 1, D, 0}, {P.w_in, P.mix_norm, (bf16_t*)(ws + WS_WIN), D, INCOLS, 2, D, 0}, {P.ffn2_w_gu, P.ffn2_norm, (bf16_t*)(ws + WS_WGU2), D, NGU, 1, D, 0},
        {P.ffn1_w_down, nullptr, (bf16_t*)(ws + WS_WD1), FF, D, 0, FF, 0}, {P.ffn2_w_down, nullptr, (bf16_t*)(ws + WS_WD2), FF, D, 0, FF, 0}, {P.w_out, nullptr, (bf16_t*)(ws + WS_WOUT), D, D, 0, D, 0},
#if USE_FOLD
        {P.w_br_sb, nullptr, (bf16_t*)(ws + WS_WSB), 384, D, 0, NOC, 0}, {P.w_br_dil, nullptr, (bf16_t*)(ws + WS_WSB), 128, D, 0, NOC, 384}, {P.w_br_x, nullptr, (bf16_t*)(ws + WS_WSB), 256, D, 0, NOC, 512}};
#else
        {P.w_br_sb, nullptr, (bf16_t*)(ws + WS_WSB2), 384, D, 0, 384, 0}, {P.w_br_dil, nullptr, (bf16_t*)(ws + WS_WDIL), 128, D, 0, 128, 0}, {P.w_br_x, nullptr, (bf16_t*)(ws + WS_WX), 256, D, 0, 256, 0}};
#endif
    for (int rpt_ = 0; rpt_ <= P0_REP_T; ++rpt_) {
    int itbase = 0;
#pragma unroll
    for (int w = 0; w < 9; ++w) { const int n_it = (items[w].K / 64) * (items[w].N / 32);
        int first = (gw - itbase % NGW + NGW) % NGW;
        for (int it = first; it < n_it; it += NGW) p0_transpose_item(items[w].W, items[w].gain, items[w].K, items[w].N, items[w].WT, items[w].kind, items[w].ldk, items[w].koff, scr, it, lane_);
        itbase += n_it; } }
    for (int rpr_ = 0; rpr_ <= P0_REP_R; ++rpr_)
    for (int m = gw; m < M; m += 2 * NGW) { const int m2 = m + NGW;
        const GAS f32x4* x0 = (const GAS f32x4*)(P.x + (size_t)m * D) + lane_; const GAS f32x4* x1 = (const GAS f32x4*)(P.x + (size_t)(m2 < M ? m2 : m) * D) + lane_;
        f32x4 v0[4], v1[4]; float s0 = 0.f, s1 = 0.f;
#pragma unroll
        for (int j = 0; j < 4; ++j) { v0[j] = x0[64 * j]; v1[j] = x1[64 * j]; }
#pragma unroll
        for (int j = 0; j < 4; ++j) { s0 += (v0[j].x * v0[j].x + v0[j].y * v0[j].y) + (v0[j].z * v0[j].z + v0[j].w * v0[j].w); s1 += (v1[j].x * v1[j].x + v1[j].y * v1[j].y) + (v1[j].z * v1[j].z + v1[j].w * v1[j].w); }
        s0 = wave_sum(s0); s1 = wave_sum(s1);
        GAS unsigned long long* o0 = (GAS unsigned long long*)((bf16_t*)(ws + WS_XB) + (size_t)m * D) + lane_;
#pragma unroll
        for (int j = 0; j < 4; ++j) o0[64 * j] = (unsigned long long)pk2(v0[j].x, v0[j].y) | ((unsigned long long)pk2(v0[j].z, v0[j].w) << 32);
        if (lane_ == 0) ((float*)(ws + WS_RSTD0))[m] = 1.0f / sqrtf(s0 * (1.0f / D) + EPS);
        if (m2 < M) { GAS unsigned long long* o1 = (GAS unsigned long long*)((bf16_t*)(ws + WS_XB) + (size_t)m2 * D) + lane_;
#pragma unroll
            for (int j = 0; j < 4; ++j) o1[64 * j] = (unsigned long long)pk2(v1[j].x, v1[j].y) | ((unsigned long long)pk2(v1[j].z, v1[j].w) << 32);
            if (lane_ == 0) ((float*)(ws + WS_RSTD0))[m2] = 1.0f / sqrtf(s1 * (1.0f / D) + EPS); } }
}

#ifndef REP_MASK
#define REP_MASK 0x0
#endif
constexpr int NPHASE = 9;
struct Args { Ptrs P; int ph_lo, ph_hi, use_bar, rep; };
__global__ void __launch_bounds__(512, 2) mega_fwd(Args args) {
    extern __shared__ __attribute__((aligned(16))) unsigned char lds[];
    Frame F;
    F.lds = (LAS unsigned char*)lds;
    F.MISC = (volatile LAS unsigned*)(F.lds + MISC_OFF);
    F.wave = __builtin_amdgcn_readfirstlane(threadIdx.x >> 6);
    F.G = gridDim.x; { const int bx = blockIdx.x; F.vcu = (F.G % 8 == 0) ? (bx % 8) * (F.G / 8) + bx / 8 : bx; }
    const Ptrs& P = args.P;
    unsigned char* ws = P.ws;
    F.ctl = (gu32*)(ws + WS_CTL);
    for (int u = F.wave * 64 + lane_now(); u < (LDS_BYTES - LDSCTL_OFF) / 4; u += 512) ((LAS unsigned*)(F.lds + LDSCTL_OFF))[u] = 0u;
    __syncthreads();
    XcdBarrier bar; bar.wave = F.wave; bar.bar = (unsigned*)(F.ctl + CW_BAR); bar.x = 0; bar.st = nullptr;
    if (args.use_bar) bar = xcd_barrier_post((unsigned*)(F.ctl + CW_BAR), F.MISC + 8, F.wave);
    const int lo = args.ph_lo, hi = args.ph_hi;
#define IN(k) (lo <= (k) && (k) < hi)
#define SEAM(k) do { if (IN(k) && IN((k) + 1)) xcd_barrier(bar); } while (0)
    bf16_t *XB = (bf16_t*)(ws + WS_XB), *OC = (bf16_t*)P.out  , *H = (bf16_t*)(ws + WS_BIG), *QKV = H, *G = (bf16_t*)(ws + WS_G);
    bf16_t* MACC = (bf16_t*)(ws + WS_BIG); float *SS1 = (float*)(ws + WS_SS1), *SS2 = (float*)(ws + WS_SS2), *RSTD0 = (float*)(ws + WS_RSTD0);
    const int cblk = (int)blockIdx.x;

    _Pragma("unroll") for (int rp_ = 0; rp_ <= ((REP_MASK >> 0) & 1); ++rp_) if (IN(0)) { if (rp_) xcd_barrier(bar); p0_prologue(F, P); } SEAM(0);
    _Pragma("unroll") for (int rp_ = 0; rp_ <= ((REP_MASK >> 1) & 1); ++rp_) if (IN(1)) { if (rp_) xcd_barrier(bar); pg8::Gemm g{XB, (const bf16_t*)(ws + WS_WGU1), M, NGU, D, D}; pg8::StaticOrder So; So.init(M, NGU, F.G, cblk);
        pg8::EpiFfnUp E{H, RSTD0, nullptr}; pg8::gemm_phase(F.lds, g, So, E, F.wave); } SEAM(1);
    _Pragma("unroll") for (int rp_ = 0; rp_ <= ((REP_MASK >> 2) & 1); ++rp_) if (IN(2)) { if (rp_) xcd_barrier(bar); pg8::Gemm g{H, (const bf16_t*)(ws + WS_WD1), M, D, FF, FF}; pg8::StaticOrder So; So.init(M, D, F.G, cblk);
        pg8::EpiRes<false, false, true> E{P.x, nullptr, nullptr, XB, SS1, 0.5f}; pg8::gemm_phase(F.lds, g, So, E, F.wave); } SEAM(2);
    _Pragma("unroll") for (int rp_ = 0; rp_ <= ((REP_MASK >> 3) & 1); ++rp_) if (IN(3)) { if (rp_) xcd_barrier(bar); pg8::Gemm g{XB, (const bf16_t*)(ws + WS_WIN), M, INCOLS, D, D}; pg8::StaticOrder So; So.init(M, INCOLS, F.G, cblk);
        pg8::EpiWin E{QKV, G, SS1, P.dil_q_gain, P.dil_k_gain, P.x_q_gain, nullptr, (bf16_t*)(ws + 57 * MiB)}; pg8::gemm_phase(F.lds, g, So, E, F.wave); } SEAM(3);
    _Pragma("unroll") for (int rp_ = 0; rp_ <= ((REP_MASK >> 4) & 1); ++rp_) if (IN(4)) { if (rp_) xcd_barrier(bar);
        LAS float* tbl = (LAS float*)(F.lds + att::LDS_TBL); const float* BIAS = (const float*)(ws + WS_BIAS); const int lane_ = lane_now();
        for (int e = F.wave * 64 + lane_; e < 6 * att::TBLN; e += 512) { const int t = e / att::TBLN, s = e % att::TBLN; tbl[e] = (s >= 1 && s <= 129) ? BIAS[t * 129 + s - 1] : att::NEG; }
        __syncthreads();
        LAS unsigned char* vst = F.lds + att::LDS_VST + F.wave * att::WSTAGE;
        const int gw = F.vcu * 8 + F.wave, NGW = F.G * 8;
        for (int id = gw; id < 2048; id += NGW) att::dil_unit(id, QKV, OC, tbl, vst, lane_);
        for (int id = gw; id < 4096; id += NGW) att::mem_unit(id, QKV, (const bf16_t*)(ws + WS_MK), (const bf16_t*)(ws + WS_MVT), OC, vst, lane_);
        for (int id = gw; id < 6144; id += NGW) att::sb_unit(id, QKV, OC, vst, lane_);
        asm volatile("s_waitcnt vmcnt(0) lgkmcnt(0)" ::: "memory"); __syncthreads();
    } SEAM(4);
    _Pragma("unroll") for (int rp_ = 0; rp_ <= ((REP_MASK >> 5) & 1); ++rp_) if (IN(5)) { if (rp_) xcd_barrier(bar); pg8::StaticOrder So; So.init(M, D, F.G, cblk);
#if USE_FOLD
        { pg8::Gemm g{OC, (const bf16_t*)(ws + WS_WSB), M, D, NOC, NOC}; pg8::EpiMerge E{G}; pg8::gemm_phase(F.lds, g, So, E, F.wave); } } SEAM(5);
#else
        _Pragma("unroll") for (int r5_ = 0; r5_ <= P5_REP; ++r5_) {
          { pg8::Gemm g{OC, (const bf16_t*)(ws + WS_WSB2), M, D, 384, NOC}; pg8::EpiBranch<0> E{G, MACC}; pg8::gemm_phase(F.lds, g, So, E, F.wave); }
          { pg8::Gemm g{OC + 384, (const bf16_t*)(ws + WS_WDIL), M, D, 128, NOC}; pg8::EpiBranch<1> E{G, MACC}; pg8::gemm_phase(F.lds, g, So, E, F.wave); }
        }
        { pg8::Gemm g{OC + 512, (const bf16_t*)(ws + WS_WX), M, D, 256, NOC}; pg8::EpiBranch<2> E{G, MACC}; pg8::gemm_phase(F.lds, g, So, E, F.wave); } } SEAM(5);
#endif
    _Pragma("unroll") for (int rp_ = 0; rp_ <= ((REP_MASK >> 6) & 1); ++rp_) if (IN(6)) { if (rp_) xcd_barrier(bar); pg8::Gemm g{G, (const bf16_t*)(ws + WS_WOUT), M, D, D, NGATE}; pg8::StaticOrder So; So.init(M, D, F.G, cblk);
        pg8::EpiRes<true, false, true> E{nullptr, XB, nullptr, XB, SS2, 1.0f}; pg8::gemm_phase(F.lds, g, So, E, F.wave); } SEAM(6);
    _Pragma("unroll") for (int rp_ = 0; rp_ <= ((REP_MASK >> 7) & 1); ++rp_) if (IN(7)) { if (rp_) xcd_barrier(bar); pg8::Gemm g{XB, (const bf16_t*)(ws + WS_WGU2), M, NGU, D, D}; pg8::StaticOrder So; So.init(M, NGU, F.G, cblk);
        pg8::EpiFfnUp E{H, nullptr, SS2}; pg8::gemm_phase(F.lds, g, So, E, F.wave); } SEAM(7);
    _Pragma("unroll") for (int rp_ = 0; rp_ <= ((REP_MASK >> 8) & 1); ++rp_) if (IN(8)) { if (rp_) xcd_barrier(bar); pg8::Gemm g{H, (const bf16_t*)(ws + WS_WD2), M, D, FF, FF}; pg8::StaticOrder So; So.init(M, D, F.G, cblk);
        pg8::EpiRes<true, true, false> E{nullptr, XB, P.out, nullptr, nullptr, 0.5f}; pg8::gemm_phase(F.lds, g, So, E, F.wave); }
#undef IN
#undef SEAM
}

#ifndef MEGA_MASK
#define MEGA_MASK 0x1ff
#endif
#ifndef ONE_LAUNCH
#define ONE_LAUNCH 1
#endif
extern "C" void kernel_launch(void* const* d_in, const int* in_sizes, int n_in, void* d_out, int out_size, void* d_ws, size_t ws_size, hipStream_t stream) {
    static int grid = 0;
    if (grid == 0) {
        if (n_in != 21 || out_size != M * D || ws_size < WS_END) { fprintf(stderr, "kernel_launch: unexpected shapes (n_in %d out %d ws %zu)\n", n_in, out_size, ws_size); grid = -1; return; }
        int dev = 0, cus = 0, per_cu = 0;
        if (hipGetDevice(&dev) != hipSuccess || hipDeviceGetAttribute(&cus, hipDeviceAttributeMultiprocessorCount, dev) != hipSuccess) { grid = -1; return; }
        if (hipFuncSetAttribute((const void*)mega_fwd, hipFuncAttributeMaxDynamicSharedMemorySize, LDS_BYTES) != hipSuccess) { fprintf(stderr, "kernel_launch: hipFuncSetAttribute failed\n"); grid = -1; return; }
        if (hipOccupancyMaxActiveBlocksPerMultiprocessor(&per_cu, (const void*)mega_fwd, 512, LDS_BYTES) != hipSuccess || per_cu < 1) { fprintf(stderr, "kernel_launch: occupancy query says %d blocks per CU\n", per_cu); grid = -1; (void)hipGetLastError(); return; }
        (void)hipGetLastError();
        grid = cus;
    }
    if (grid < 0) return;
    Args a{};
    { const float** pp = (const float**)&a.P; for (int i = 0; i < 21; ++i) pp[i] = (const float*)d_in[i]; }
    a.P.out = (float*)d_out; a.P.ws = (unsigned char*)d_ws;
    unsigned char* ws = a.P.ws; const Ptrs& P = a.P;
    (void)hipMemsetAsync(ws + WS_CTL, 0, CTL_ZERO_BYTES, stream);
    if (ONE_LAUNCH && MEGA_MASK == 0x1ff) { a.ph_lo = 0; a.ph_hi = NPHASE; a.use_bar = 1; hipLaunchKernelGGL(mega_fwd, dim3(grid), dim3(512), LDS_BYTES, stream, a); return; }
    bf16_t* MACC = (bf16_t*)(ws + WS_BIG); float *SS1 = (float*)(ws + WS_SS1), *SS2 = (float*)(ws + WS_SS2), *RSTD0 = (float*)(ws + WS_RSTD0), *BIAS = (float*)(ws + WS_BIAS);
    bf16_t *MK = (bf16_t*)(ws + WS_MK), *MVT = (bf16_t*)(ws + WS_MVT), *XB = (bf16_t*)(ws + WS_XB), *OC = XB, *H = (bf16_t*)(ws + WS_BIG), *QKV = H, *G = (bf16_t*)(ws + WS_G);
    for (int p = 0; p < NPHASE; ++p) {
        const bool mega = (MEGA_MASK >> p) & 1;
        if (mega || (p == 0 && MEGA_MASK != 0)) { a.ph_lo = p; a.ph_hi = p + 1; a.use_bar = 0; hipLaunchKernelGGL(mega_fwd, dim3(grid), dim3(512), LDS_BYTES, stream, a); }
        if (mega) continue;
        switch (p) {
        case 0: nv::rowprep<<<M / 4, 256, 0, stream>>>(P.x, XB, RSTD0); nv::bias_tab<<<1, 192, 0, stream>>>(P.rel_bias, BIAS); nv::memkv<<<MROWS, 512, 0, stream>>>(P.mem, P.mem_norm, P.w_mem_kv, P.x_k_gain, MK, MVT); break;
        case 1: nv::ffn_up<<<dim3(FF / 64, M / 64), 256, 0, stream>>>(XB, P.ffn1_w_gu, P.ffn1_norm, RSTD0, nullptr, H); break;
        case 2: nv::gemm_res<<<dim3(D / 64, M / 64), 256, 0, stream>>>(H, FF, FF, P.ffn1_w_down, P.x, 0.5f, P.out, XB, SS1); break;
        case 3: nv::win<<<dim3(INCOLS / 64, M / 64), 256, 0, stream>>>(XB, P.w_in, P.mix_norm, SS1, P.dil_q_gain, P.dil_k_gain, P.x_q_gain, QKV, G); break;
        case 4: nv::sb_attn<<<dim3(S / 64, 6, NB), 64, 0, stream>>>(QKV, OC); nv::dil_attn<<<dim3(S / 64, 2, NB), 64, 0, stream>>>(QKV, BIAS, OC); nv::mem_attn<<<dim3(S / 64, 4, NB), 64, 0, stream>>>(QKV, MK, MVT, OC); break;
        case 5: nv::merge<<<dim3(D / 64, M / 64), 256, 0, stream>>>(OC, P.w_br_sb, P.w_br_dil, P.w_br_x, G); break;
        case 6: nv::gemm_res<<<dim3(D / 64, M / 64), 256, 0, stream>>>(G, NGATE, D, P.w_out, P.out, 1.0f, P.out, XB, SS2); break;
        case 7: nv::ffn_up<<<dim3(FF / 64, M / 64), 256, 0, stream>>>(XB, P.ffn2_w_gu, P.ffn2_norm, nullptr, SS2, H); break;
        case 8: nv::gemm_res<<<dim3(D / 64, M / 64), 256, 0, stream>>>(H, FF, FF, P.ffn2_w_down, P.out, 0.5f, P.out, nullptr, nullptr); break;
        }
    }
}
```

Before: 1.873 ms.

## Pipeline epilogue loads, attention V reads, weight transpose; pad QKV stride; move gate sigmoid

Several changes land together. The residual and branch-merge GEMM epilogues now issue all their global loads for a half-tile before doing any math. The attention kernels read the V fragments from LDS before the QK MMA, and the stick-breaking and dilated loops are double-buffered across tiles with simplified diagonal masking. The weight-transpose prologue prefetches the next item into registers, the QKV row stride is padded from 2560 to 2624 to avoid bank or channel conflicts, and cross-lane reductions use permlane32_swap. The gate sigmoid moves from the in-projection epilogue into the branch epilogue, so it is computed on load rather than store; this adds register pressure and some repeated work, and adds unused touch and replay debug hooks.

```diff
diff --git a/kernel.hip b/kernel.hip
--- a/kernel.hip
+++ b/kernel.hip
@@ -6,6 +6,7 @@
 constexpr int FF = 2816, NGU = 2 * FF;
 constexpr int HD = 64;
 constexpr int NQKV = 2560, NGATE = 3072, INCOLS = NQKV + NGATE;
+constexpr int QKVP = 2624;
 constexpr int NMEM = 256, MROWS = NB * NMEM;
 constexpr int NOC = 768;
 constexpr float EPS = 1e-6f;
@@ -23,10 +24,10 @@
 constexpr size_t WS_MK = 54 * MiB, WS_MVT = 55 * MiB;
 constexpr size_t WS_XB = 64 * MiB;
 constexpr size_t WS_BIG = 128 * MiB;
-constexpr size_t WS_G = 288 * MiB;
-constexpr size_t WS_END = 480 * MiB;
+constexpr size_t WS_G = 296 * MiB;
+constexpr size_t WS_END = 488 * MiB;
 static_assert(WS_WGU1 + (size_t)NGU * D * 2 <= WS_WD1 && WS_WD1 + (size_t)D * FF * 2 <= WS_WIN && WS_WIN + (size_t)INCOLS * D * 2 <= WS_WGU2 && WS_WGU2 + (size_t)NGU * D * 2 <= WS_WD2 &&
-              WS_WD2 + (size_t)D * FF * 2 <= WS_WOUT && WS_WOUT + (size_t)D * D * 2 <= WS_WSB && WS_XB + (size_t)M * D * 2 <= WS_BIG && WS_BIG + (size_t)M * NQKV * 2 <= WS_G && WS_G + (size_t)M * NGATE * 2 <= WS_END, "d_ws map");
+              WS_WD2 + (size_t)D * FF * 2 <= WS_WOUT && WS_WOUT + (size_t)D * D * 2 <= WS_WSB && WS_XB + (size_t)M * D * 2 <= WS_BIG && WS_BIG + (size_t)M * QKVP * 2 <= WS_G && WS_G + (size_t)M * NGATE * 2 <= WS_END, "d_ws map");
 
 __device__ const unsigned char T5B[3][129] = {
  {0,1,2,3,4,5,6,7,8,9,10,11,12,13,14,15,16,16,16,16,16,16,17,17,17,17,17,17,17,17,18,18,18,18,18,18,18,18,18,18,19,19,19,19,19,19,19,19,19,19,19,19,19,19,20,20,20,20,20,20,20,20,20,20,20,20,20,20,20,20,20,20,20,21,21,21,21,21,21,21,21,21,21,21,21,21,21,21,21,21,21,21,21,21,21,21,21,21,21,22,22,22,22,22,22,22,22,22,22,22,22,22,22,22,22,22,22,22,22,22,22,22,22,22,22,22,22,22,22},
@@ -229,7 +230,7 @@
 __device__ __forceinline__ float row_rstd(const float* rstd, const float* ss, int row) { return rstd ? rstd[row] : __builtin_amdgcn_rsqf(ss[row] * (1.0f / D) + EPS); }
 
 struct EpiFfnUp {
-    static constexpr bool PERM = true, FOLD = false, EPI_TWICE = false, EPI_DRY = false;
+    static constexpr bool PERM = true, FOLD = false, EPI_TWICE = false, EPI_DRY = false; static constexpr int TOUCH = 0;
     bf16_t* H; const float* rstd; const float* ss;
     __device__ __forceinline__ void operator()(const f32x4 (&acc)[2][2][4][2], const Unit& u, int wr, int wc, int fr, int fq) const {
         const int row0 = u.pm * BM + wr * 64 + fr, col0 = u.pn * 128 + wc * 32 + 8 * fq;
@@ -247,33 +248,44 @@
 };
 template <bool RES_BF16, bool OUT_F32, bool OUT_BF16> struct EpiRes {
     static constexpr bool PERM = false, FOLD = false, EPI_TWICE = false, EPI_DRY = false;
+    static constexpr int TOUCH = 0;
     const float* resf; const bf16_t* resb; float* out; bf16_t* xb; float* ss; float alpha;
+    __device__ __forceinline__ void touch(const Unit& u, int k, int wid, int lane, PG8_LAS unsigned char* lds) const {
+        const int L = wid * (RES_BF16 ? 128 : 256) + k * 64 + lane, row = RES_BF16 ? (L >> 2) : (L >> 3), seg = RES_BF16 ? (L & 3) : (L & 7);
+        const char* src = RES_BF16 ? (const char*)(resb + (size_t)(u.pm * BM + row) * D + u.pn * BM + seg * 64) : (const char*)(resf + (size_t)(u.pm * BM + row) * D + u.pn * BM + seg * 32);
+        __builtin_amdgcn_global_load_lds((const unsigned*)src, (PG8_LAS unsigned*)(lds + 131072 + 2048 + wid * 256), 4, 0, 0);
+    }
     __device__ __forceinline__ void operator()(const f32x4 (&acc)[2][2][4][2], const Unit& u, int wr, int wc, int fr, int fq) const {
         const int row0 = u.pm * BM + wr * 64 + fr, col0 = u.pn * BM + wc * 32 + 4 * fq;
 #pragma unroll
-        for (int ai = 0; ai < 2; ++ai)
-#pragma unroll
-            for (int m = 0; m < 4; ++m) { const int row = row0 + ai * HALF + m * 16; const size_t off = (size_t)row * D + col0; float s = 0.f; f32x4 rv[2][2];
+        for (int ai = 0; ai < 2; ++ai) {
+            f32x4 rvf[RES_BF16 ? 1 : 4][2][2]; u32x2 rvb[RES_BF16 ? 4 : 1][2][2];
+#pragma unroll
+            for (int m = 0; m < 4; ++m) { const size_t off = (size_t)(row0 + ai * HALF + m * 16) * D + col0;
 #pragma unroll
                 for (int bj = 0; bj < 2; ++bj)
 #pragma unroll
+                    for (int n = 0; n < 2; ++n) { if (RES_BF16) rvb[m][bj][n] = *(const u32x2*)(resb + off + bj * HALF + n * 16); else rvf[m][bj][n] = *(const f32x4*)(resf + off + bj * HALF + n * 16); } }
+            asm volatile("" ::: "memory");
+#pragma unroll
+            for (int m = 0; m < 4; ++m) { const int row = row0 + ai * HALF + m * 16; const size_t off = (size_t)row * D + col0; float s = 0.f;
+#pragma unroll
+                for (int bj = 0; bj < 2; ++bj)
+#pragma unroll
                     for (int n = 0; n < 2; ++n) {
-                        if (RES_BF16) { const u32x2 w = *(const u32x2*)(resb + off + bj * HALF + n * 16);
-                            rv[bj][n] = (f32x4){__uint_as_float(w.x << 16), __uint_as_float(w.x & 0xffff0000u), __uint_as_float(w.y << 16), __uint_as_float(w.y & 0xffff0000u)}; }
-                        else rv[bj][n] = *(const f32x4*)(resf + off + bj * HALF + n * 16); }
-#pragma unroll
-                for (int bj = 0; bj < 2; ++bj)
-#pragma unroll
-                    for (int n = 0; n < 2; ++n) { const f32x4 o = rv[bj][n] + acc[ai][bj][m][n] * alpha;
+                        f32x4 rv;
+                        if (RES_BF16) { const u32x2 w = rvb[m][bj][n]; rv = (f32x4){__uint_as_float(w.x << 16), __uint_as_float(w.x & 0xffff0000u), __uint_as_float(w.y << 16), __uint_as_float(w.y & 0xffff0000u)}; }
+                        else rv = rvf[m][bj][n];
+                        const f32x4 o = rv + acc[ai][bj][m][n] * alpha;
                         if (OUT_F32) *(f32x4*)(out + off + bj * HALF + n * 16) = o;
                         s += (o[0] * o[0] + o[1] * o[1]) + (o[2] * o[2] + o[3] * o[3]);
                         if (OUT_BF16) { u32x2 w; w.x = cvt_pk_bf16(o[0], o[1]); w.y = cvt_pk_bf16(o[2], o[3]); *(u32x2*)(xb + off + bj * HALF + n * 16) = w; } }
-                if (ss) { s += __shfl_xor(s, 16); s += __shfl_xor(s, 32); if (fq == 0) atomicAdd(ss + row, s); }
-                asm volatile("" ::: "memory"); }
+                if (ss) { s += __shfl_xor(s, 16); s += __shfl_xor(s, 32); if (fq == 0) atomicAdd(ss + row, s); } }
+            asm volatile("" ::: "memory"); }
     }
 };
 struct EpiWin {
-    static constexpr bool PERM = true, FOLD = false, EPI_TWICE = false, EPI_DRY = false;
+    static constexpr bool PERM = true, FOLD = false, EPI_TWICE = false, EPI_DRY = false; static constexpr int TOUCH = 0;
     bf16_t* QKV; bf16_t* G; const float* ss1; const float *gq, *gk, *gxq; bf16_t* dry; bf16_t* drybase;
     __device__ __forceinline__ void operator()(const f32x4 (&acc)[2][2][4][2], const Unit& u, int wr, int wc, int fr, int fq) const {
         const int row0 = u.pm * BM + wr * 64 + fr;
@@ -285,8 +297,7 @@
                 for (int m = 0; m < 4; ++m) { const int row = row0 + ai * HALF + m * 16; const float r = row_rstd(nullptr, ss1, row);
 #pragma unroll
                     for (int bj = 0; bj < 2; ++bj) { const f32x4 v0 = acc[ai][bj][m][0] * r, v1 = acc[ai][bj][m][1] * r; u32x4 w;
-                        w.x = cvt_pk_bf16(fast_sigmoid(v0[0]), fast_sigmoid(v0[1])); w.y = cvt_pk_bf16(fast_sigmoid(v0[2]), fast_sigmoid(v0[3]));
-                        w.z = cvt_pk_bf16(fast_sigmoid(v1[0]), fast_sigmoid(v1[1])); w.w = cvt_pk_bf16(fast_sigmoid(v1[2]), fast_sigmoid(v1[3]));
+                        w.x = cvt_pk_bf16(v0[0], v0[1]); w.y = cvt_pk_bf16(v0[2], v0[3]); w.z = cvt_pk_bf16(v1[0], v1[1]); w.w = cvt_pk_bf16(v1[2], v1[3]);
                         *(u32x4*)(dry ? dry + ((fr + 16 * fq) * 8) : G + (size_t)row * NGATE + col0 + bj * 32) = w; } }
             return;
         }
@@ -312,32 +323,44 @@
 #pragma unroll
                 for (int bj = 0; bj < 2; ++bj) { const f32x4 v0 = v[bj][0] * mul[bj][0] * hr, v1 = v[bj][1] * mul[bj][1] * hr; u32x4 w;
                     w.x = cvt_pk_bf16(v0[0], v0[1]); w.y = cvt_pk_bf16(v0[2], v0[3]); w.z = cvt_pk_bf16(v1[0], v1[1]); w.w = cvt_pk_bf16(v1[2], v1[3]);
-                    *(u32x4*)(dry ? dry + ((fr + 16 * fq) * 8) : QKV + (size_t)row * NQKV + head * 64 + bj * 32 + 8 * fq) = w; } }
+                    *(u32x4*)(dry ? dry + ((fr + 16 * fq) * 8) : QKV + (size_t)row * QKVP + head * 64 + bj * 32 + 8 * fq) = w; } }
     }
 };
 template <int STEP> struct EpiBranch {
-    static constexpr bool PERM = false, FOLD = false, EPI_TWICE = false, EPI_DRY = false;
+    static constexpr bool PERM = false, FOLD = false, EPI_TWICE = false, EPI_DRY = false; static constexpr int TOUCH = 0;
     bf16_t* G; bf16_t* macc;
     static __device__ __forceinline__ f32x4 up4(u32x2 w) { return (f32x4){__uint_as_float(w.x << 16), __uint_as_float(w.x & 0xffff0000u), __uint_as_float(w.y << 16), __uint_as_float(w.y & 0xffff0000u)}; }
     __device__ __forceinline__ void operator()(const f32x4 (&acc)[2][2][4][2], const Unit& u, int wr, int wc, int fr, int fq) const {
         const int row0 = u.pm * BM + wr * 64 + fr, col0 = u.pn * BM + wc * 32 + 4 * fq;
 #pragma unroll
-        for (int ai = 0; ai < 2; ++ai)
+        for (int ai = 0; ai < 2; ++ai) {
+            u32x2 gw[4][2][2], mw[STEP > 0 ? 4 : 1][2][2];
 #pragma unroll
             for (int m = 0; m < 4; ++m) { const int row = row0 + ai * HALF + m * 16;
 #pragma unroll
                 for (int bj = 0; bj < 2; ++bj)
 #pragma unroll
-                    for (int n = 0; n < 2; ++n) { const int col = col0 + bj * HALF + n * 16; bf16_t* gp = G + (size_t)row * NGATE + col; bf16_t* mp = macc + (size_t)row * D + col;
-                        f32x4 v = up4(*(const u32x2*)(gp + STEP * D)) * acc[ai][bj][m][n];
-                        if (STEP > 0) v += up4(*(const u32x2*)mp);
+                    for (int n = 0; n < 2; ++n) { const int col = col0 + bj * HALF + n * 16; gw[m][bj][n] = *(const u32x2*)(G + (size_t)row * NGATE + col + STEP * D);
+                        if (STEP > 0) mw[m][bj][n] = *(const u32x2*)(macc + (size_t)row * D + col); } }
+            asm volatile("" ::: "memory");
+#pragma unroll
+            for (int m = 0; m < 4; ++m) { const int row = row0 + ai * HALF + m * 16;
+#pragma unroll
+                for (int bj = 0; bj < 2; ++bj)
+#pragma unroll
+                    for (int n = 0; n < 2; ++n) { const int col = col0 + bj * HALF + n * 16;
+                        f32x4 g = up4(gw[m][bj][n]);
+#pragma unroll
+                        for (int i = 0; i < 4; ++i) g[i] = fast_sigmoid(g[i]);
+                        f32x4 v = g * acc[ai][bj][m][n];
+                        if (STEP > 0) v += up4(mw[m][bj][n]);
                         u32x2 w; w.x = cvt_pk_bf16(v[0], v[1]); w.y = cvt_pk_bf16(v[2], v[3]);
-                        if (STEP < 2) *(u32x2*)mp = w; else *(u32x2*)gp = w; }
-                asm volatile("" ::: "memory"); }
+                        if (STEP < 2) *(u32x2*)(macc + (size_t)row * D + col) = w; else *(u32x2*)(G + (size_t)row * NGATE + col) = w; } }
+            asm volatile("" ::: "memory"); }
     }
 };
 struct EpiMerge {
-    static constexpr bool PERM = false, FOLD = true, EPI_TWICE = false, EPI_DRY = false;
+    static constexpr bool PERM = false, FOLD = true, EPI_TWICE = false, EPI_DRY = false; static constexpr int TOUCH = 0;
     static constexpr int F1 = 6, F2 = 8, NT = 12;
     bf16_t* G;
     static __device__ __forceinline__ f32x4 ldg(const bf16_t* p) { const u32x2 w = *(const u32x2*)p;
@@ -448,7 +471,7 @@
             PG8_SCHED; E.fold(acc, cur, 1, wr, wc, fr, fq); PG8_SCHED;
             PG8_KTILE2(8); PG8_KTILE2(10);
         } else {
-            for (int t = 0; t < nt; t += 2) PG8_KTILE2(t);
+            for (int t = 0; t < nt; t += 2) { if constexpr (Epi::TOUCH > 0) { if (t < 2 * Epi::TOUCH) E.touch(cur, t >> 1, wid, lane, lds); } PG8_KTILE2(t); }
         }
         if (wr == 0) PG8_BAR;
         E(acc, cur, wr, wc, fr, fq);
@@ -526,14 +549,20 @@
 }
 typedef short v4i16_t __attribute__((ext_vector_type(4)));
 __device__ __forceinline__ s16x4 vtr(ATT_LAS const unsigned char* p) { return __builtin_bit_cast(s16x4, __builtin_amdgcn_ds_read_tr16_b64_v4i16((ATT_LAS v4i16_t*)p)); }
-__device__ __forceinline__ void pv_lds(f32x16 (&o)[2], ATT_LAS const unsigned char* vb, const bf16x8 (&pw)[2]) {
+__device__ __forceinline__ void read_vfrag(bf16x8 (&vf)[2][2], ATT_LAS const unsigned char* vb) {
 #pragma unroll
     for (int s = 0; s < 2; ++s)
 #pragma unroll
         for (int d0 = 0; d0 < 2; ++d0) { const s16x4 lo = vtr(vb + (16 * s) * VSTRIDE + 64 * d0), hi = vtr(vb + (16 * s + 8) * VSTRIDE + 64 * d0);
-            const bf16x8 vf = {lo[0], lo[1], lo[2], lo[3], hi[0], hi[1], hi[2], hi[3]};
-            o[d0] = __builtin_amdgcn_mfma_f32_32x32x16_bf16(vf, pw[s], o[d0], 0, 0, 0); }
-}
+            vf[s][d0] = (bf16x8){lo[0], lo[1], lo[2], lo[3], hi[0], hi[1], hi[2], hi[3]}; }
+}
+__device__ __forceinline__ void pv_mma(f32x16 (&o)[2], const bf16x8 (&vf)[2][2], const bf16x8 (&pw)[2]) {
+#pragma unroll
+    for (int s = 0; s < 2; ++s)
+#pragma unroll
+        for (int d0 = 0; d0 < 2; ++d0) o[d0] = __builtin_amdgcn_mfma_f32_32x32x16_bf16(vf[s][d0], pw[s], o[d0], 0, 0, 0);
+}
+__device__ __forceinline__ float swap32(float x) { const auto rr = __builtin_amdgcn_permlane32_swap(__float_as_uint(x), __float_as_uint(x), false, false); return __uint_as_float((__builtin_amdgcn_mbcnt_hi(~0u, __builtin_amdgcn_mbcnt_lo(~0u, 0u)) < 32u) ? rr[1] : rr[0]); }
 __device__ __forceinline__ void pack_p(bf16x8 (&pw)[2], const f32x16& p) {
 #pragma unroll
     for (int s = 0; s < 2; ++s) { u32x4 w; w.x = cvtpk(p[8 * s], p[8 * s + 1]); w.y = cvtpk(p[8 * s + 2], p[8 * s + 3]); w.z = cvtpk(p[8 * s + 4], p[8 * s + 5]); w.w = cvtpk(p[8 * s + 6], p[8 * s + 7]);
@@ -543,7 +572,7 @@
     float tm = fmaxf(fmaxf(p[0], p[1]), fmaxf(p[2], p[3]));
 #pragma unroll
     for (int r = 4; r < 16; r += 4) tm = fmaxf(tm, fmaxf(fmaxf(p[r], p[r + 1]), fmaxf(p[r + 2], p[r + 3])));
-    tm = fmaxf(tm, __shfl_xor(tm, 32));
+    { const auto rr = __builtin_amdgcn_permlane32_swap(__float_as_uint(tm), __float_as_uint(tm), false, false); tm = fmaxf(__uint_as_float(rr[0]), __uint_as_float(rr[1])); }
     const float mn = fmaxf(m, tm), al = __builtin_amdgcn_exp2f(m - mn); m = mn;
     float s = 0.f;
 #pragma unroll
@@ -562,39 +591,37 @@
             *(u32x2*)(orow + 32 * d0 + 8 * g + 4 * hi) = w; }
 }
 
-__device__ __forceinline__ void sb_unit(int id, const bf16_t* QKV, bf16_t* OC, ATT_LAS unsigned char* vst, int lane) {
+template <bool DRY = false> __device__ __forceinline__ void sb_unit(int id, const bf16_t* QKV, bf16_t* OC, ATT_LAS unsigned char* vst, int lane) {
+    asm volatile("" : "+v"(lane));
     const int bh = id >> 8, qt = id & 255, b = bh / 6, h = bh - 6 * b, t0 = qt * 32, i = lane & 31, hi = lane >> 5;
-    const bf16_t* base = QKV + (size_t)b * S * NQKV + h * 64;
-    bf16x8 qf[4]; load_frag4(qf, base + (size_t)(t0 + i) * NQKV, hi);
+    const bf16_t* base = QKV + (size_t)b * S * QKVP + h * 64;
+    bf16x8 qf[4]; load_frag4(qf, base + (size_t)(t0 + i) * QKVP, hi);
     f32x16 o[2];
 #pragma unroll
     for (int r = 0; r < 16; ++r) { o[0][r] = 0.f; o[1][r] = 0.f; }
     ATT_LAS const unsigned char* vb = vst + KSTAGE + (4 * hi + ((lane & 15) >> 2)) * VSTRIDE + ((lane >> 4) & 1) * 32 + (lane & 3) * 8;
     float c = 0.f;
-    TileRegs tn;
-    load_tile(tn, [&](int r) { return base + 384 + (size_t)(t0 + r) * NQKV; }, [&](int r) { return base + 768 + (size_t)(t0 + r) * NQKV; }, lane);
-#pragma unroll 1
-    for (int k0 = t0; ; k0 -= 32) {
-        const TileRegs tc = tn;
-        const bool more = k0 >= 32;
-        if (more) { const int kn = k0 - 32; load_tile(tn, [&](int r) { return base + 384 + (size_t)(kn + r) * NQKV; }, [&](int r) { return base + 768 + (size_t)(kn + r) * NQKV; }, lane); }
+#define SB_LOAD(T_, k_) load_tile(T_, [&](int r) { return base + 384 + (size_t)((k_) + r) * QKVP; }, [&](int r) { return base + 768 + (size_t)((k_) + r) * QKVP; }, lane)
+    auto tile = [&](const int k0, TileRegs& tr, const int knext) __attribute__((always_inline)) -> bool {
         asm volatile("s_waitcnt lgkmcnt(0)" ::: "memory");
-        stage_tile(vst, tc, lane);
+        stage_tile(vst, tr, lane);
+        if (knext >= 0 && !DRY) SB_LOAD(tr, knext);
         asm volatile("s_waitcnt lgkmcnt(0)" ::: "memory");
-        bf16x8 kf[4]; read_kfrag(kf, vst, lane);
+        bf16x8 kf[4], vf[2][2]; read_kfrag(kf, vst, lane); read_vfrag(vf, vb);
         f32x16 z = qk_tile(kf, qf);
         float w[16];
         const bool diag = (k0 == t0);
 #pragma unroll
         for (int r = 0; r < 16; ++r) { const float zz = z[r], e = __builtin_amdgcn_exp2f(-fabsf(zz)), l2 = __builtin_amdgcn_logf(1.0f + e);
-            float sp = fmaxf(zz, 0.f) + l2, lb = fminf(zz, 0.f) - l2;
-            if (diag && !(crow(r, hi) < i)) { sp = 0.f; lb = NEG; }
-            w[r] = sp; z[r] = lb; }
+            w[r] = fmaxf(zz, 0.f) + l2; z[r] = fminf(zz, 0.f) - l2; }
+        if (diag) { int ii = i - 4 * hi; asm volatile("" : "+v"(ii));
+#pragma unroll
+            for (int r = 0; r < 16; ++r) if (!((r & 3) + 8 * (r >> 2) < ii)) { w[r] = 0.f; z[r] = NEG; } }
         float a[16], T[4], Tp[4];
 #pragma unroll
         for (int g = 0; g < 4; ++g) { a[4 * g + 3] = 0.f; a[4 * g + 2] = w[4 * g + 3]; a[4 * g + 1] = a[4 * g + 2] + w[4 * g + 2]; a[4 * g] = a[4 * g + 1] + w[4 * g + 1]; T[g] = a[4 * g] + w[4 * g]; }
 #pragma unroll
-        for (int g = 0; g < 4; ++g) Tp[g] = __shfl_xor(T[g], 32);
+        for (int g = 0; g < 4; ++g) { const auto rr = __builtin_amdgcn_permlane32_swap(__float_as_uint(T[g]), __float_as_uint(T[g]), false, false); Tp[g] = __uint_as_float(hi == 0 ? rr[1] : rr[0]); }
         const float p3 = T[3] + Tp[3], p2 = T[2] + Tp[2], p1 = T[1] + Tp[1], p0 = T[0] + Tp[0];
         float cum[4]; cum[3] = 0.f; cum[2] = p3; cum[1] = p3 + p2; cum[0] = cum[1] + p1; const float total = cum[0] + p0;
         f32x16 p;
@@ -604,42 +631,48 @@
             for (int j = 0; j < 4; ++j) p[4 * g + j] = __builtin_amdgcn_exp2f(z[4 * g + j] + (bg - a[4 * g + j])); }
         c -= total;
         bf16x8 pw[2]; pack_p(pw, p);
-        asm volatile("s_waitcnt lgkmcnt(0)" ::: "memory");
-        pv_lds(o, vb, pw);
-        if (!more || __all(c < -150.0f)) break;
-    }
-    store_o(o, 1.0f, OC + (size_t)(b * S + t0 + i) * NOC + h * 64, hi);
+        pv_mma(o, vf, pw);
+        return k0 < 32 || __all(c < -150.0f);
+    };
+    TileRegs ta, tb;
+    SB_LOAD(ta, t0); if (t0 >= 32) SB_LOAD(tb, t0 - 32);
+#pragma unroll 1
+    for (int k0 = t0; ; k0 -= 64) {
+        if (tile(k0, ta, k0 - 64)) break;
+        if (tile(k0 - 32, tb, k0 - 96)) break;
+    }
+#undef SB_LOAD
+    store_o(o, 1.0f, OC + (size_t)(DRY ? ((b * S + t0 + i) & 4095) : (b * S + t0 + i)) * NOC + h * 64, hi);
 }
 
 __device__ __forceinline__ void dil_tile(int T, int& g, int& kt) { if (T < 5) { g = 2; kt = T; } else if (T < 13) { g = 1; kt = T - 5; } else { g = 0; kt = T - 13; } }
 __device__ __forceinline__ void dil_unit(int id, const bf16_t* QKV, bf16_t* OC, ATT_LAS const float* tbl, ATT_LAS unsigned char* vst, int lane) {
+    asm volatile("" : "+v"(lane));
     const int b = id >> 9, hh = (id >> 8) & 1, blk = (id >> 4) & 15, res = id & 15, i = lane & 31, hi = lane >> 5;
     const int tb = 512 * blk + res, tq = tb + 16 * i;
-    const bf16_t* base = QKV + (size_t)b * S * NQKV;
+    const bf16_t* base = QKV + (size_t)b * S * QKVP;
     f32x16 o[2];
 #pragma unroll
     for (int r = 0; r < 16; ++r) { o[0][r] = 0.f; o[1][r] = 0.f; }
     ATT_LAS const unsigned char* vb = vst + KSTAGE + (4 * hi + ((lane & 15) >> 2)) * VSTRIDE + ((lane >> 4) & 1) * 32 + (lane & 3) * 8;
     float m = NEG, zl = 0.f;
-    bf16x8 qf[4]; TileRegs tn;
-#define DIL_LOAD(T_) do { int g_, kt_; dil_tile((T_), g_, kt_); const int sh_ = 2 * g_, hd_ = 2 * g_ + hh, rg_ = tb & ((1 << sh_) - 1), Jt_ = (tb >> sh_) - 128 + 32 * kt_, Jm_ = (S >> sh_) - 1; \
-        auto krow_ = [&](int r) { int J_ = Jt_ + r; J_ = J_ < 0 ? 0 : J_; J_ = J_ > Jm_ ? Jm_ : J_; return base + (size_t)(rg_ + (J_ << sh_)) * NQKV + 1536 + hd_ * 64; }; \
-        load_tile(tn, krow_, [&](int r) { return krow_(r) + 384; }, lane); } while (0)
-    DIL_LOAD(0);
+    bf16x8 qf[4];
+#define DIL_LOAD(R_, T_) do { int g_, kt_; dil_tile((T_), g_, kt_); const int sh_ = 2 * g_, hd_ = 2 * g_ + hh, rg_ = tb & ((1 << sh_) - 1), Jt_ = (tb >> sh_) - 128 + 32 * kt_, Jm_ = (S >> sh_) - 1; \
+        auto krow_ = [&](int r) { int J_ = Jt_ + r; J_ = J_ < 0 ? 0 : J_; J_ = J_ > Jm_ ? Jm_ : J_; return base + (size_t)(rg_ + (J_ << sh_)) * QKVP + 1536 + hd_ * 64; }; \
+        load_tile(R_, krow_, [&](int r) { return krow_(r) + 384; }, lane); } while (0)
     int gprev = -1;
-#pragma unroll 1
-    for (int T = 0; T < 33; ++T) {
+    auto tile = [&](const int T, TileRegs& tr) __attribute__((always_inline)) {
         int g, kt; dil_tile(T, g, kt);
         const int sh = 2 * g, sq = 16 >> sh, Jt0 = (tb >> sh) - 128 + 32 * kt;
-        if (g != gprev) { load_frag4(qf, base + (size_t)tq * NQKV + 1152 + (2 * g + hh) * 64, hi); gprev = g; }
-        const TileRegs tc = tn;
-        if (T + 1 < 33) DIL_LOAD(T + 1);
-        if (Jt0 + 31 < 0) continue;
+        if (g != gprev) { load_frag4(qf, base + (size_t)tq * QKVP + 1152 + (2 * g + hh) * 64, hi); gprev = g; }
+        const bool skip = Jt0 + 31 < 0;
+        asm volatile("s_waitcnt lgkmcnt(0)" ::: "memory");
+        if (!skip) stage_tile(vst, tr, lane);
+        if (T + 2 < 33) DIL_LOAD(tr, T + 2);
+        if (skip) return;
         ATT_LAS const float* tb_g = tbl + (g * 2 + hh) * TBLN + 1;
         asm volatile("s_waitcnt lgkmcnt(0)" ::: "memory");
-        stage_tile(vst, tc, lane);
-        asm volatile("s_waitcnt lgkmcnt(0)" ::: "memory");
-        bf16x8 kf[4]; read_kfrag(kf, vst, lane);
+        bf16x8 kf[4], vf[2][2]; read_kfrag(kf, vst, lane); read_vfrag(vf, vb);
         f32x16 p = qk_tile(kf, qf);
         const int c0 = sq * i + 128 - 32 * kt - 4 * hi;
 #pragma unroll
@@ -647,17 +680,24 @@
             float bv = tb_g[idx]; if (Jt0 + 4 * hi + kk < 0) bv = NEG; p[r] += bv; }
         softmax_step(p, m, zl, o);
         bf16x8 pw[2]; pack_p(pw, p);
-        asm volatile("s_waitcnt lgkmcnt(0)" ::: "memory");
-        pv_lds(o, vb, pw);
+        pv_mma(o, vf, pw);
+    };
+    TileRegs ta, tbq;
+    DIL_LOAD(ta, 0); DIL_LOAD(tbq, 1);
+#pragma unroll 1
+    for (int T = 0; T < 33; T += 2) {
+        tile(T, ta);
+        if (T + 1 < 33) tile(T + 1, tbq);
     }
 #undef DIL_LOAD
-    const float Z = zl + __shfl_xor(zl, 32);
+    float Z; { const auto rr = __builtin_amdgcn_permlane32_swap(__float_as_uint(zl), __float_as_uint(zl), false, false); Z = __uint_as_float(rr[0]) + __uint_as_float(rr[1]); }
     store_o(o, 1.0f / Z, OC + (size_t)(b * S + tq) * NOC + 384 + hh * 64, hi);
 }
 
 __device__ __forceinline__ void mem_unit(int id, const bf16_t* QKV, const bf16_t* MK, const bf16_t* MV, bf16_t* OC, ATT_LAS unsigned char* vst, int lane) {
+    asm volatile("" : "+v"(lane));
     const int b = id >> 10, head = (id >> 8) & 3, qt = id & 255, t0 = qt * 32, i = lane & 31, hi = lane >> 5;
-    bf16x8 qf[4]; load_frag4(qf, QKV + (size_t)(b * S + t0 + i) * NQKV + 2304 + head * 64, hi);
+    bf16x8 qf[4]; load_frag4(qf, QKV + (size_t)(b * S + t0 + i) * QKVP + 2304 + head * 64, hi);
     f32x16 o[2];
 #pragma unroll
     for (int r = 0; r < 16; ++r) { o[0][r] = 0.f; o[1][r] = 0.f; }
@@ -673,13 +713,13 @@
         asm volatile("s_waitcnt lgkmcnt(0)" ::: "memory");
         stage_tile(vst, tc, lane);
         asm volatile("s_waitcnt lgkmcnt(0)" ::: "memory");
-        bf16x8 kf[4]; read_kfrag(kf, vst, lane);
+        bf16x8 kf[4], vf[2][2]; read_kfrag(kf, vst, lane); read_vfrag(vf, vb);
         f32x16 p = qk_tile(kf, qf);
         softmax_step(p, m, zl, o);
         bf16x8 pw[2]; pack_p(pw, p);
-        pv_lds(o, vb, pw);
-    }
-    const float Z = zl + __shfl_xor(zl, 32);
+        pv_mma(o, vf, pw);
+    }
+    float Z; { const auto rr = __builtin_amdgcn_permlane32_swap(__float_as_uint(zl), __float_as_uint(zl), false, false); Z = __uint_as_float(rr[0]) + __uint_as_float(rr[1]); }
     store_o(o, 1.0f / Z, OC + (size_t)(b * S + t0 + i) * NOC + 512 + head * 64, hi);
 }
 }
@@ -779,10 +819,15 @@
     if (kind == 2) return (n0 & ~255) + (((n0 >> 5) & 1) << 7) + (((n0 >> 6) & 3) << 5);
     return n0;
 }
-__device__ __forceinline__ void p0_transpose_item(const float* W, const float* gain, int K, int N, bf16_t* WT, int kind, int ldk, int koff, LAS float* scr, int item, int lane) {
+__device__ __forceinline__ void p0_item_load(float (&v)[32], const float* W, const float* gain, int N, int item, int lane) {
     const int nblk = N / 32, kb = item / nblk, nb = item % nblk, k0 = 64 * kb, n0 = 32 * nb;
 #pragma unroll
-    for (int i = 0; i < 32; ++i) { const int kk = 2 * i + (lane >> 5); const float g = gain ? gain[k0 + kk] : 1.0f; scr[kk * 33 + (lane & 31)] = W[(size_t)(k0 + kk) * N + n0 + (lane & 31)] * g; }
+    for (int i = 0; i < 32; ++i) { const int kk = 2 * i + (lane >> 5); const float g = gain ? gain[k0 + kk] : 1.0f; v[i] = W[(size_t)(k0 + kk) * N + n0 + (lane & 31)] * g; }
+}
+__device__ __forceinline__ void p0_item_finish(const float (&v)[32], int N, bf16_t* WT, int kind, int ldk, int koff, LAS float* scr, int item, int lane) {
+    const int nblk = N / 32, kb = item / nblk, nb = item % nblk, k0 = 64 * kb, n0 = 32 * nb;
+#pragma unroll
+    for (int i = 0; i < 32; ++i) scr[(2 * i + (lane >> 5)) * 33 + (lane & 31)] = v[i];
     LDS_WAIT(); asm volatile("" ::: "memory");
     const int c = lane & 7, r0 = dest_row(kind, n0);
 #pragma unroll
@@ -809,6 +854,15 @@
 }
 #ifndef USE_FOLD
 #define USE_FOLD 0
+#endif
+#ifndef P4_REP_DIL
+#define P4_REP_DIL 0
+#endif
+#ifndef P4_REP_MEM
+#define P4_REP_MEM 0
+#endif
+#ifndef P4_REP_SB
+#define P4_REP_SB 0
 #endif
 #ifndef P5_REP
 #define P5_REP 0
@@ -878,13 +932,30 @@
 #else
         {P.w_br_sb, nullptr, (bf16_t*)(ws + WS_WSB2), 384, D, 0, 384, 0}, {P.w_br_dil, nullptr, (bf16_t*)(ws + WS_WDIL), 128, D, 0, 128, 0}, {P.w_br_x, nullptr, (bf16_t*)(ws + WS_WX), 256, D, 0, 256, 0}};
 #endif
-    for (int rpt_ = 0; rpt_ <= P0_REP_T; ++rpt_) {
-    int itbase = 0;
-#pragma unroll
-    for (int w = 0; w < 9; ++w) { const int n_it = (items[w].K / 64) * (items[w].N / 32);
-        int first = (gw - itbase % NGW + NGW) % NGW;
-        for (int it = first; it < n_it; it += NGW) p0_transpose_item(items[w].W, items[w].gain, items[w].K, items[w].N, items[w].WT, items[w].kind, items[w].ldk, items[w].koff, scr, it, lane_);
-        itbase += n_it; } }
+    {
+        int cum[10]; cum[0] = 0;
+#pragma unroll
+        for (int w = 0; w < 9; ++w) cum[w + 1] = cum[w] + (items[w].K / 64) * (items[w].N / 32);
+        const int total = cum[9];
+        float va[32], vb[32];
+#define P0_LOCATE(G_, w_) int w_ = 0; _Pragma("unroll") for (int q_ = 1; q_ < 9; ++q_) w_ += ((G_) >= cum[q_]) ? 1 : 0
+#define P0_LOAD(V_, G_) do { P0_LOCATE(G_, w__); const float* W__ = items[0].W; const float* g__ = items[0].gain; int N__ = items[0].N, c__ = 0; \
+            _Pragma("unroll") for (int q_ = 1; q_ < 9; ++q_) if (w__ == q_) { W__ = items[q_].W; g__ = items[q_].gain; N__ = items[q_].N; c__ = cum[q_]; } \
+            p0_item_load(V_, W__, g__, N__, (G_) - c__, lane_); } while (0)
+#define P0_FINISH(V_, G_) do { P0_LOCATE(G_, w__); bf16_t* T__ = items[0].WT; int N__ = items[0].N, k__ = items[0].kind, l__ = items[0].ldk, o__ = items[0].koff, c__ = 0; \
+            _Pragma("unroll") for (int q_ = 1; q_ < 9; ++q_) if (w__ == q_) { T__ = items[q_].WT; N__ = items[q_].N; k__ = items[q_].kind; l__ = items[q_].ldk; o__ = items[q_].koff; c__ = cum[q_]; } \
+            p0_item_finish(V_, N__, T__, k__, l__, o__, scr, (G_) - c__, lane_); } while (0)
+        int G = gw;
+        if (G < total) P0_LOAD(va, G);
+        for (; G < total; G += 2 * NGW) {
+            if (G + NGW < total) P0_LOAD(vb, G + NGW);
+            P0_FINISH(va, G);
+            if (G + NGW < total) { if (G + 2 * NGW < total) P0_LOAD(va, G + 2 * NGW); P0_FINISH(vb, G + NGW); }
+        }
+#undef P0_LOCATE
+#undef P0_LOAD
+#undef P0_FINISH
+    }
     for (int rpr_ = 0; rpr_ <= P0_REP_R; ++rpr_)
     for (int m = gw; m < M; m += 2 * NGW) { const int m2 = m + NGW;
         const GAS f32x4* x0 = (const GAS f32x4*)(P.x + (size_t)m * D) + lane_; const GAS f32x4* x1 = (const GAS f32x4*)(P.x + (size_t)(m2 < M ? m2 : m) * D) + lane_;
@@ -934,7 +1005,7 @@
     _Pragma("unroll") for (int rp_ = 0; rp_ <= ((REP_MASK >> 1) & 1); ++rp_) if (IN(1)) { if (rp_) xcd_barrier(bar); pg8::Gemm g{XB, (const bf16_t*)(ws + WS_WGU1), M, NGU, D, D}; pg8::StaticOrder So; So.init(M, NGU, F.G, cblk);
         pg8::EpiFfnUp E{H, RSTD0, nullptr}; pg8::gemm_phase(F.lds, g, So, E, F.wave); } SEAM(1);
     _Pragma("unroll") for (int rp_ = 0; rp_ <= ((REP_MASK >> 2) & 1); ++rp_) if (IN(2)) { if (rp_) xcd_barrier(bar); pg8::Gemm g{H, (const bf16_t*)(ws + WS_WD1), M, D, FF, FF}; pg8::StaticOrder So; So.init(M, D, F.G, cblk);
-        pg8::EpiRes<false, false, true> E{P.x, nullptr, nullptr, XB, SS1, 0.5f}; pg8::gemm_phase(F.lds, g, So, E, F.wave); } SEAM(2);
+        pg8::EpiRes<false, false, true> E{P.x, nullptr, nullptr, XB, rp_ ? nullptr : SS1, 0.5f}; pg8::gemm_phase(F.lds, g, So, E, F.wave); } SEAM(2);
     _Pragma("unroll") for (int rp_ = 0; rp_ <= ((REP_MASK >> 3) & 1); ++rp_) if (IN(3)) { if (rp_) xcd_barrier(bar); pg8::Gemm g{XB, (const bf16_t*)(ws + WS_WIN), M, INCOLS, D, D}; pg8::StaticOrder So; So.init(M, INCOLS, F.G, cblk);
         pg8::EpiWin E{QKV, G, SS1, P.dil_q_gain, P.dil_k_gain, P.x_q_gain, nullptr, (bf16_t*)(ws + 57 * MiB)}; pg8::gemm_phase(F.lds, g, So, E, F.wave); } SEAM(3);
     _Pragma("unroll") for (int rp_ = 0; rp_ <= ((REP_MASK >> 4) & 1); ++rp_) if (IN(4)) { if (rp_) xcd_barrier(bar);
@@ -943,9 +1014,14 @@
         __syncthreads();
         LAS unsigned char* vst = F.lds + att::LDS_VST + F.wave * att::WSTAGE;
         const int gw = F.vcu * 8 + F.wave, NGW = F.G * 8;
+        for (int rq_ = 0; rq_ <= P4_REP_DIL; ++rq_)
         for (int id = gw; id < 2048; id += NGW) att::dil_unit(id, QKV, OC, tbl, vst, lane_);
+        for (int rq_ = 0; rq_ <= P4_REP_MEM; ++rq_)
         for (int id = gw; id < 4096; id += NGW) att::mem_unit(id, QKV, (const bf16_t*)(ws + WS_MK), (const bf16_t*)(ws + WS_MVT), OC, vst, lane_);
         for (int id = gw; id < 6144; id += NGW) att::sb_unit(id, QKV, OC, vst, lane_);
+#if P4_REP_SB
+        for (int id = gw; id < 6144; id += NGW) att::sb_unit<true>(id, QKV, (bf16_t*)(ws + 56 * MiB), vst, lane_);
+#endif
         asm volatile("s_waitcnt vmcnt(0) lgkmcnt(0)" ::: "memory"); __syncthreads();
     } SEAM(4);
     _Pragma("unroll") for (int rp_ = 0; rp_ <= ((REP_MASK >> 5) & 1); ++rp_) if (IN(5)) { if (rp_) xcd_barrier(bar); pg8::StaticOrder So; So.init(M, D, F.G, cblk);
```

Measured after the change: 1.776 ms. 5.2% less time.
